# Optimization experiments

Measured on AMD Instinct MI355X. Metric: run time of the kernel, lower is better.

Reference implementation:

```python
"""Hybrid bidirectional encoder trunk, DEPTH consecutive layers.

Each layer: sandwich RMSNorm -> ONE combined input projection whose columns are
partitioned among four parallel head groups (A: differential attention, B: multi-head
latent attention, C: GQA with qk-RMSNorm and 2-D axial rotary, D: LongNet dilated
sliding-window attention) -> head-group outputs concatenated -> ONE output projection
-> post RMSNorm -> residual add; then sandwich-normed dense SwiGLU FFN. A T5 relative
position bias table (32 buckets, one column per head of A and D) is shared by all layers.
All mixers are bidirectional.

Inputs: x (BATCH, SEQ, D_MODEL) float32; per-layer weights stacked on a leading DEPTH axis.
Output: (BATCH, SEQ, D_MODEL).
"""
import math
import jax
import jax.numpy as jnp
from jax import lax
import numpy as np

D_MODEL = 2048
BATCH = 1
SEQ = 16384
DEPTH = 4

HEAD_DIM = 128
HEADS_PER_MIXER = D_MODEL // HEAD_DIM // 4
D_MIX = 4 * HEADS_PER_MIXER * HEAD_DIM
Q_BLOCK = 128
GRID_W = 64
NORM_EPS = 1e-6
ROPE_THETA = 10000.0

A_HEADS = HEADS_PER_MIXER
A_HALF = HEAD_DIM // 2
B_HEADS = HEADS_PER_MIXER
B_Q_RANK = 512
B_KV_RANK = 256
B_NOPE = 128
B_ROPE = 64
B_V = HEAD_DIM
C_HEADS = HEADS_PER_MIXER
C_KV_HEADS = C_HEADS // 2
D_HEADS = HEADS_PER_MIXER
D_PATTERNS = ((128, 1), (512, 4), (2048, 16))
D_PAD = max(w // 2 for w, _ in D_PATTERNS)

REL_BUCKETS = 32
REL_MAX_DIST = 1024
REL_HEADS = A_HEADS + D_HEADS

FFN_HIDDEN = -(-(8 * D_MODEL) // (3 * 256)) * 256

A_W = A_HEADS * HEAD_DIM
C_QW = C_HEADS * HEAD_DIM
C_KVW = C_KV_HEADS * HEAD_DIM
D_W = D_HEADS * HEAD_DIM
IN_SIZES = (A_W, A_W, A_W, B_Q_RANK, B_KV_RANK, B_ROPE, C_QW, C_KVW, C_KVW, D_W, D_W, D_W)
IN_COLS = sum(IN_SIZES)
SPLIT_POINTS = tuple(sum(IN_SIZES[:i + 1]) for i in range(len(IN_SIZES) - 1))


def _rmsnorm(x, g):
    xf = x.astype(jnp.float32)
    y = xf * lax.rsqrt(jnp.mean(xf * xf, axis=-1, keepdims=True) + NORM_EPS)
    return (y * g.astype(jnp.float32)).astype(x.dtype)


def _rope_cos_sin(pos, dim):
    inv = ROPE_THETA ** (-jnp.arange(0, dim, 2, dtype=jnp.float32) / dim)
    ang = pos.astype(jnp.float32)[:, None] * inv[None, :]
    return jnp.cos(ang), jnp.sin(ang)


def _apply_rope(x, cos, sin):
    half = x.shape[-1] // 2
    x1 = x[..., :half].astype(jnp.float32)
    x2 = x[..., half:].astype(jnp.float32)
    c = cos[None, :, None, :]
    s = sin[None, :, None, :]
    return jnp.concatenate([x1 * c - x2 * s, x2 * c + x1 * s], axis=-1).astype(x.dtype)


def _axial_rope(x, cos_r, sin_r, cos_c, sin_c):
    half = x.shape[-1] // 2
    return jnp.concatenate([_apply_rope(x[..., :half], cos_r, sin_r),
                            _apply_rope(x[..., half:], cos_c, sin_c)], axis=-1)


def _t5_bucket(rel):
    half = REL_BUCKETS // 2
    max_exact = half // 2
    ret = jnp.where(rel > 0, half, 0)
    n = jnp.abs(rel)
    nf = jnp.maximum(n, max_exact).astype(jnp.float32)
    large = max_exact + (jnp.log(nf / max_exact) / math.log(REL_MAX_DIST / max_exact)
                         * (half - max_exact)).astype(jnp.int32)
    large = jnp.minimum(large, half - 1)
    return ret + jnp.where(n < max_exact, n, large)


def _blocked_attention(q, k, v):
    b, s, hq, dq = q.shape
    hk = k.shape[2]
    g = hq // hk
    nb = s // Q_BLOCK
    scale = dq ** -0.5
    qblocks = jnp.swapaxes(q.reshape(b, nb, Q_BLOCK, hk, g, dq), 0, 1)

    def block(qb):
        logits = jnp.einsum('bqhgd,bkhd->bhgqk', qb, k).astype(jnp.float32) * scale
        p = jax.nn.softmax(logits, axis=-1)
        return jnp.einsum('bhgqk,bkhd->bqhgd', p.astype(v.dtype), v)

    o = lax.map(block, qblocks)
    return jnp.swapaxes(o, 0, 1).reshape(b, s, hq, v.shape[-1])


def _diff_attention(q, k, v, lam, bias_table):
    b, s = q.shape[0], q.shape[1]
    nb = s // Q_BLOCK
    scale = A_HALF ** -0.5
    kpos = jnp.arange(s, dtype=jnp.int32)
    qblocks = jnp.swapaxes(q.reshape(b, nb, Q_BLOCK, A_HEADS, 2, A_HALF), 0, 1)
    starts = jnp.arange(nb, dtype=jnp.int32) * Q_BLOCK

    def block(args):
        qb, start = args
        qpos = start + jnp.arange(Q_BLOCK, dtype=jnp.int32)
        bias = bias_table[_t5_bucket(kpos[None, :] - qpos[:, None])].astype(jnp.float32)
        logits = jnp.einsum('bqhmd,bkhmd->bmhqk', qb, k).astype(jnp.float32) * scale
        logits = logits + jnp.transpose(bias, (2, 0, 1))[None, None]
        p = jax.nn.softmax(logits, axis=-1)
        w = p[:, 0] - lam * p[:, 1]
        return jnp.einsum('bhqk,bkhd->bqhd', w.astype(v.dtype), v)

    o = lax.map(block, (qblocks, starts))
    return jnp.swapaxes(o, 0, 1).reshape(b, s, A_HEADS, HEAD_DIM)


def _dilated_offsets():
    rows = []
    for w, r in D_PATTERNS:
        n = (w // 2) // r
        rows.append(np.arange(-n, n + 1, dtype=np.int32) * r)
    return jnp.asarray(np.stack(rows))


def _dilated_attention(q, k, v, bias_table):
    b, s, h, d = q.shape
    nb = s // Q_BLOCK
    scale = d ** -0.5
    offs = _dilated_offsets()
    bias = jnp.transpose(bias_table[_t5_bucket(offs)], (0, 2, 1)).astype(jnp.float32)
    pad = ((0, 0), (D_PAD, D_PAD), (0, 0), (0, 0))
    kp = jnp.pad(k, pad)
    vp = jnp.pad(v, pad)
    qblocks = jnp.swapaxes(q.reshape(b, nb, Q_BLOCK, h, d), 0, 1)
    starts = jnp.arange(nb, dtype=jnp.int32) * Q_BLOCK

    def block(args):
        qb, start = args
        qpos = start + jnp.arange(Q_BLOCK, dtype=jnp.int32)
        kpos = qpos[:, None, None] + offs[None]
        valid = (kpos >= 0) & (kpos < s)
        kg = kp[:, kpos + D_PAD]
        vg = vp[:, kpos + D_PAD]
        logits = jnp.einsum('bqhd,bqpjhd->bqphj', qb, kg).astype(jnp.float32) * scale + bias[None, None]
        logits = jnp.where(valid[None, :, :, None, :], logits, -jnp.inf)
        lse = jax.nn.logsumexp(logits, axis=-1)
        p = jnp.exp(logits - lse[..., None])
        o = jnp.einsum('bqphj,bqpjhd->bqphd', p.astype(v.dtype), vg)
        alpha = jax.nn.softmax(lse, axis=2)
        return jnp.einsum('bqph,bqphd->bqhd', alpha.astype(v.dtype), o)

    o = lax.map(block, (qblocks, starts))
    return jnp.swapaxes(o, 0, 1).reshape(b, s, h, d)


def setup_inputs(seed: int = 0) -> dict:
    key = jax.random.key(seed)
    ks = jax.random.split(key, 18)
    f32 = jnp.float32

    def nrm(k, shape, scale):
        return jax.random.normal(k, shape, f32) * scale

    def gain(k, shape):
        return 1.0 + 0.02 * jax.random.normal(k, shape, f32)

    return {
        'x': nrm(ks[0], (BATCH, SEQ, D_MODEL), 1.0),
        'rel_bias': nrm(ks[1], (REL_BUCKETS, REL_HEADS), 0.5),
        'norm_mix_pre': gain(ks[2], (DEPTH, D_MODEL)),
        'norm_mix_post': gain(ks[3], (DEPTH, D_MODEL)),
        'norm_ffn_pre': gain(ks[4], (DEPTH, D_MODEL)),
        'norm_ffn_post': gain(ks[5], (DEPTH, D_MODEL)),
        'w_in': nrm(ks[6], (DEPTH, D_MODEL, IN_COLS), D_MODEL ** -0.5),
        'diff_lambda': nrm(ks[7], (DEPTH, 4, A_HALF), 0.1),
        'diff_subln': gain(ks[8], (DEPTH, HEAD_DIM)),
        'mla_q_norm': gain(ks[9], (DEPTH, B_Q_RANK)),
        'mla_kv_norm': gain(ks[10], (DEPTH, B_KV_RANK)),
        'mla_w_uq': nrm(ks[11], (DEPTH, B_Q_RANK, B_HEADS * (B_NOPE + B_ROPE)), B_Q_RANK ** -0.5),
        'mla_w_ukv': nrm(ks[12], (DEPTH, B_KV_RANK, B_HEADS * (B_NOPE + B_V)), B_KV_RANK ** -0.5),
        'gqa_q_norm': gain(ks[13], (DEPTH, HEAD_DIM)),
        'gqa_k_norm': gain(ks[14], (DEPTH, HEAD_DIM)),
        'w_out': nrm(ks[15], (DEPTH, D_MIX, D_MODEL), D_MIX ** -0.5),
        'w_gate_up': nrm(ks[16], (DEPTH, D_MODEL, 2 * FFN_HIDDEN), D_MODEL ** -0.5),
        'w_down': nrm(ks[17], (DEPTH, FFN_HIDDEN, D_MODEL), FFN_HIDDEN ** -0.5),
    }


def reference(x, rel_bias, norm_mix_pre, norm_mix_post, norm_ffn_pre, norm_ffn_post, w_in,
              diff_lambda, diff_subln, mla_q_norm, mla_kv_norm, mla_w_uq, mla_w_ukv,
              gqa_q_norm, gqa_k_norm, w_out, w_gate_up, w_down):
    b, s, _ = x.shape
    rows = s // GRID_W
    pos = jnp.arange(s, dtype=jnp.int32)
    row_idx = jnp.repeat(jnp.arange(rows, dtype=jnp.int32), GRID_W)
    col_idx = pos % GRID_W
    cos_1d, sin_1d = _rope_cos_sin(pos, B_ROPE)
    cos_r, sin_r = _rope_cos_sin(row_idx, HEAD_DIM // 2)
    cos_c, sin_c = _rope_cos_sin(col_idx, HEAD_DIM // 2)
    bias_a = rel_bias[:, :A_HEADS]
    bias_d = rel_bias[:, A_HEADS:]

    for l in range(DEPTH):
        h = _rmsnorm(x, norm_mix_pre[l])
        (a_q, a_k, a_v, b_cq, b_ckv, b_kpe, c_q, c_k, c_v, d_q, d_k, d_v) = jnp.split(
            h @ w_in[l], SPLIT_POINTS, axis=-1)

        lam_init = 0.8 - 0.6 * math.exp(-0.3 * l)
        lv = diff_lambda[l].astype(jnp.float32)
        lam = jnp.exp(jnp.sum(lv[0] * lv[1])) - jnp.exp(jnp.sum(lv[2] * lv[3])) + lam_init
        o_a = _diff_attention(a_q.reshape(b, s, A_HEADS, 2, A_HALF),
                              a_k.reshape(b, s, A_HEADS, 2, A_HALF),
                              a_v.reshape(b, s, A_HEADS, HEAD_DIM), lam, bias_a)
        o_a = _rmsnorm(o_a, diff_subln[l]) * (1.0 - lam_init)

        q_b = (_rmsnorm(b_cq, mla_q_norm[l]) @ mla_w_uq[l]).reshape(b, s, B_HEADS, B_NOPE + B_ROPE)
        kv_b = (_rmsnorm(b_ckv, mla_kv_norm[l]) @ mla_w_ukv[l]).reshape(b, s, B_HEADS, B_NOPE + B_V)
        q_b = jnp.concatenate([q_b[..., :B_NOPE], _apply_rope(q_b[..., B_NOPE:], cos_1d, sin_1d)], axis=-1)
        k_pe = jnp.broadcast_to(_apply_rope(b_kpe[:, :, None, :], cos_1d, sin_1d), (b, s, B_HEADS, B_ROPE))
        k_b = jnp.concatenate([kv_b[..., :B_NOPE], k_pe], axis=-1)
        o_b = _blocked_attention(q_b, k_b, kv_b[..., B_NOPE:])

        q_c = _axial_rope(_rmsnorm(c_q.reshape(b, s, C_HEADS, HEAD_DIM), gqa_q_norm[l]), cos_r, sin_r, cos_c, sin_c)
        k_c = _axial_rope(_rmsnorm(c_k.reshape(b, s, C_KV_HEADS, HEAD_DIM), gqa_k_norm[l]), cos_r, sin_r, cos_c, sin_c)
        o_c = _blocked_attention(q_c, k_c, c_v.reshape(b, s, C_KV_HEADS, HEAD_DIM))

        o_d = _dilated_attention(d_q.reshape(b, s, D_HEADS, HEAD_DIM),
                                 d_k.reshape(b, s, D_HEADS, HEAD_DIM),
                                 d_v.reshape(b, s, D_HEADS, HEAD_DIM), bias_d)

        mix = jnp.concatenate([o_a, o_b, o_c, o_d], axis=2).reshape(b, s, D_MIX)
        x = x + _rmsnorm(mix @ w_out[l], norm_mix_post[l])

        h = _rmsnorm(x, norm_ffn_pre[l])
        gate, up = jnp.split(h @ w_gate_up[l], 2, axis=-1)
        x = x + _rmsnorm((jax.nn.silu(gate) * up) @ w_down[l], norm_ffn_post[l])
    return x
```

## Files before the change

### kernel.hip

```cpp
#include <hip/hip_runtime.h>
#include <hip/hip_cooperative_groups.h>
#include <cstdio>
#include <cstdint>
namespace cg = cooperative_groups;

#ifndef MK_MULTI
#define MK_MULTI 0
#endif
#ifndef MK_PHMASK
#define MK_PHMASK 0xFFFFF
#endif
#define PHON(k) constexpr (((MK_PHMASK) >> (k)) & 1)
#ifndef MK_DUP_GEMM
#define MK_DUP_GEMM 1
#endif
#ifndef MK_DUP_ATT
#define MK_DUP_ATT 1
#endif

typedef unsigned short bf16_t;
typedef short bf16x8 __attribute__((ext_vector_type(8)));
typedef short s16x4 __attribute__((ext_vector_type(4)));
typedef float f32x2 __attribute__((ext_vector_type(2)));
typedef float f32x4 __attribute__((ext_vector_type(4)));
typedef float f32x16 __attribute__((ext_vector_type(16)));
typedef unsigned u32x2 __attribute__((ext_vector_type(2)));
typedef unsigned u32x4 __attribute__((ext_vector_type(4)));
#define LAS __attribute__((address_space(3)))

constexpr int S = 16384, DM = 2048, DEPTH = 4, NPROJ = 4928, LDP = 5120, FF = 5632, NGU = 2 * FF;
constexpr float EPS = 1e-6f;
constexpr int C_AQ = 0, C_AK = 512, C_AV = 1024, C_BCQ = 1536, C_BCKV = 2048, C_BKPE = 2304, C_CQ = 2368, C_CK = 2880, C_CV = 3136, C_DQ = 3392, C_DK = 3904, C_DV = 4416;
constexpr int TOFF = 1408, TBLN = 2824;

constexpr size_t MiB = 1u << 20;
constexpr size_t WS_PAR = 0, WS_TBLA = 1 * MiB, WS_TBLD = 1 * MiB + 65536, WS_COS = 2 * MiB, WS_SIN = 4 * MiB;
constexpr size_t WS_BAR = 6 * MiB, WS_BAR_BYTES = 16384;
constexpr size_t WS_W = 8 * MiB, LW = 96 * MiB;
constexpr size_t W_IN = 0, W_UQ = 20 * MiB, W_UKV = 21 * MiB, W_OUT = 22 * MiB, W_GU = 30 * MiB, W_D = 74 * MiB;
constexpr size_t WS_H = 392 * MiB, WS_PROJ = 456 * MiB, WS_CQN = 616 * MiB, WS_CKVN = 632 * MiB, WS_KPE = 640 * MiB, WS_QC = 642 * MiB, WS_KC = 658 * MiB;
constexpr size_t WS_QB = 666 * MiB, WS_KVB = 690 * MiB, WS_MIX = 722 * MiB, WS_Y = 786 * MiB, WS_HID = 914 * MiB, WS_TMP = 1090 * MiB, WS_END = 1122 * MiB;

constexpr int LDS_ST_OFF = 163840 - 16;
constexpr int LDS_BYTES = 163840;

__device__ __forceinline__ float bf2f(unsigned short b) { return __uint_as_float(((unsigned)b) << 16); }
__device__ __forceinline__ unsigned f2bf(float f) { unsigned u = __float_as_uint(f); return (u + 0x7fffu + ((u >> 16) & 1u)) >> 16; }
__device__ __forceinline__ unsigned pk2(float lo, float hi) { return f2bf(lo) | (f2bf(hi) << 16); }
__device__ __forceinline__ unsigned cvt_pk_bf16(float lo, float hi) { unsigned r; asm volatile("v_cvt_pk_bf16_f32 %0, %1, %2" : "=v"(r) : "v"(lo), "v"(hi)); return r; }
__device__ __forceinline__ int lane_id_v() { int l; asm volatile("v_mbcnt_lo_u32_b32 %0, -1, 0\n\tv_mbcnt_hi_u32_b32 %0, -1, %0" : "=v"(l)); return l; }
template <int M> __device__ __forceinline__ float swz_xor(float v) { return __int_as_float(__builtin_amdgcn_ds_swizzle(__float_as_int(v), (M << 10) | 0x1f)); }
__device__ __forceinline__ float wave_sum(float v) {
    v += swz_xor<1>(v); v += swz_xor<2>(v); v += swz_xor<4>(v); v += swz_xor<8>(v); v += swz_xor<16>(v);
    auto rr = __builtin_amdgcn_permlane32_swap(__float_as_uint(v), __float_as_uint(v), false, false);
    return __uint_as_float(rr[0]) + __uint_as_float(rr[1]);
}

namespace pg8 {
constexpr int BM = 256, BK = 64, HALF = 128, HTB = HALF * BK * 2, STAGE_BYTES = 8 * HTB, NXCD = 8, WGM = 8;
__host__ __device__ __forceinline__ int lds_byte(int r, int c) { const int st = (r >> 4) * 2 + (c >> 5), rr = r & 15, cc = c & 31, ob = rr * 64 + cc * 2; return st * 1024 + (ob ^ (((ob >> 9) & 1) << 5)); }
__host__ __device__ __forceinline__ void stage_rc(int b, int& R, int& C) { const int st = b / 1024, sb = b % 1024, swz = sb ^ (((sb >> 9) & 1) << 5); R = (st >> 1) * 16 + swz / 64; C = (st & 1) * 32 + (swz % 64) / 2; }
__host__ __device__ __forceinline__ int perm32(int rho) { const int n = rho >> 4, i = rho & 15; return 8 * (i >> 2) + 4 * n + (i & 3); }

struct Unit { int pm, pn; };
struct Gemm { const bf16_t* A; const bf16_t* Bt; int M, N, K; };

struct StaticOrder {
    int nM, nN, nwg, G, c;
    __host__ __device__ void init(int M, int N, int G_, int c_) { nM = M / BM; nN = N / BM; nwg = nM * nN; G = G_; c = c_; }
    __host__ __device__ bool next(int i, Unit& u) const {
        const long L = (long)i * G + c; if (L >= nwg) return false;
        int wgid = (int)L; { const int q = nwg / NXCD, r = nwg % NXCD, xcd = wgid % NXCD, off = wgid / NXCD; wgid = (xcd < r ? xcd * (q + 1) : r * (q + 1) + (xcd - r) * q) + off; }
        const int nig = WGM * nN, gid = wgid / nig, fm = gid * WGM, gsz = (nM - fm) < WGM ? (nM - fm) : WGM;
        u.pm = fm + ((wgid % nig) % gsz); u.pn = (wgid % nig) / gsz; return true;
    }
    __device__ __forceinline__ void a_ready(const Unit&) const {}
    __device__ __forceinline__ void done(const Unit&) const {}
};

struct EpiBf16 {
    static constexpr bool PERM = true, AFTER_DRAIN = false;
    bf16_t* O; int ldc;
    __device__ __forceinline__ void operator()(const f32x4 (&acc)[2][2][4][2], const Unit& u, int wr, int wc, int fr, int fq) const {
        const int row0 = u.pm * BM + wr * 64 + fr; const int col0 = u.pn * BM + wc * 32 + 8 * fq;
#pragma unroll
        for (int ai = 0; ai < 2; ++ai)
#pragma unroll
            for (int m = 0; m < 4; ++m) { bf16_t* rowp = O + (size_t)(row0 + ai * HALF + m * 16) * ldc + col0;
#pragma unroll
                for (int bj = 0; bj < 2; ++bj) { const f32x4 v0 = acc[ai][bj][m][0], v1 = acc[ai][bj][m][1];
                    u32x4 w; w.x = cvt_pk_bf16(v0[0], v0[1]); w.y = cvt_pk_bf16(v0[2], v0[3]); w.z = cvt_pk_bf16(v1[0], v1[1]); w.w = cvt_pk_bf16(v1[2], v1[3]);
                    *(u32x4*)(rowp + bj * HALF) = w; } }
    }
};
struct EpiF32 {
    static constexpr bool PERM = false, AFTER_DRAIN = false;
    float* O; int ldc;
    __device__ __forceinline__ void operator()(const f32x4 (&acc)[2][2][4][2], const Unit& u, int wr, int wc, int fr, int fq) const {
        const int row0 = u.pm * BM + wr * 64 + fr; const int col0 = u.pn * BM + wc * 32 + 4 * fq;
#pragma unroll
        for (int ai = 0; ai < 2; ++ai)
#pragma unroll
            for (int m = 0; m < 4; ++m) { float* rowp = O + (size_t)(row0 + ai * HALF + m * 16) * ldc + col0;
#pragma unroll
                for (int bj = 0; bj < 2; ++bj)
#pragma unroll
                    for (int n = 0; n < 2; ++n) *(f32x4*)(rowp + bj * HALF + n * 16) = acc[ai][bj][m][n]; }
    }
};
__device__ __forceinline__ float silu_mul(float g, float u) {
    const float e = __builtin_amdgcn_exp2f(-g * 1.4426950408889634f);
    return g * __builtin_amdgcn_rcpf(1.0f + e) * u;
}
struct EpiSwiGLU {
    static constexpr bool PERM = true, AFTER_DRAIN = false;
    bf16_t* O; int ldc;
    __device__ __forceinline__ void operator()(const f32x4 (&acc)[2][2][4][2], const Unit& u, int wr, int wc, int fr, int fq) const {
        const int row0 = u.pm * BM + wr * 64 + fr; const int col0 = u.pn * HALF + wc * 32 + 8 * fq;
#pragma unroll
        for (int ai = 0; ai < 2; ++ai)
#pragma unroll
            for (int m = 0; m < 4; ++m) { bf16_t* rowp = O + (size_t)(row0 + ai * HALF + m * 16) * ldc + col0;
                const f32x4 g0 = acc[ai][0][m][0], g1 = acc[ai][0][m][1], u0 = acc[ai][1][m][0], u1 = acc[ai][1][m][1];
                u32x4 w; w.x = cvt_pk_bf16(silu_mul(g0[0], u0[0]), silu_mul(g0[1], u0[1])); w.y = cvt_pk_bf16(silu_mul(g0[2], u0[2]), silu_mul(g0[3], u0[3]));
                w.z = cvt_pk_bf16(silu_mul(g1[0], u1[0]), silu_mul(g1[1], u1[1])); w.w = cvt_pk_bf16(silu_mul(g1[2], u1[2]), silu_mul(g1[3], u1[3]));
                *(u32x4*)rowp = w; }
    }
};

template <class Epi, class Sched, bool ALIGN_EPI = false, bool SP2 = false>
__device__ __forceinline__ void gemm_phase(LAS unsigned char* lds, const Gemm g, const Sched& S, const Epi& E, const int wave0) {
    int tid_ = wave0 * 64 + lane_id_v();
    const int tid = tid_, wid = __builtin_amdgcn_readfirstlane(tid >> 6), lane = tid & 63, wr = wid >> 2, wc = wid & 3, fr = lane & 15, fq = lane >> 4;
    int K_ = g.K; asm volatile("" : "+s"(K_));
    const int K = K_, nt = K / BK;
    unsigned voffA[2], voffB[2];
#pragma unroll
    for (int i = 0; i < 2; ++i) { int R, C; stage_rc(tid * 16 + i * 8192, R, C); const int Rb = Epi::PERM ? ((R & ~31) + perm32(R & 31)) : R;
        voffA[i] = (unsigned)(R * K + C) * 2u; voffB[i] = (unsigned)(Rb * K + C) * 2u; }
    const size_t kstep = (size_t)(BK * 2);
    const size_t hstep = (size_t)HALF * K * 2;
    const size_t tstep = 2 * hstep;
    const unsigned ldsw = (unsigned)wid * 1024u;
    const int aoff = lds_byte(wr * 64 + fr, fq * 8), boff = lds_byte(wc * 32 + fr, fq * 8);
#define PG8_SA(b, h) (((b) * 2 + (h)) * HTB)
#define PG8_SB(b, h) ((4 + (b) * 2 + (h)) * HTB)
#define PG8_STAGE(bufoff, gbase, voff) do { _Pragma("unroll") for (int _i = 0; _i < 2; ++_i) \
        __builtin_amdgcn_global_load_lds((const unsigned*)((const char*)(gbase) + (voff)[_i]), (LAS unsigned*)(lds + (bufoff) + ldsw + _i * 8192), 16, 0, 0); } while (0)
#define PG8_LDA(dst, b, h) do { _Pragma("unroll") for (int m = 0; m < 4; ++m) _Pragma("unroll") for (int k = 0; k < 2; ++k) dst[m][k] = *(const LAS bf16x8*)(lds + PG8_SA(b, h) + aoff + m * 2048 + k * 1024); } while (0)
#define PG8_LDB(dst, b, h) do { _Pragma("unroll") for (int n = 0; n < 2; ++n) _Pragma("unroll") for (int k = 0; k < 2; ++k) dst[n][k] = *(const LAS bf16x8*)(lds + PG8_SB(b, h) + boff + n * 2048 + k * 1024); } while (0)
#define PG8_MMA(ai, bj, At, Bt) do { __builtin_amdgcn_s_setprio(1); _Pragma("unroll") for (int m = 0; m < 4; ++m) _Pragma("unroll") for (int n = 0; n < 2; ++n) _Pragma("unroll") for (int k = 0; k < 2; ++k) \
        acc[ai][bj][m][n] = __builtin_amdgcn_mfma_f32_16x16x32_bf16(Bt[n][k], At[m][k], acc[ai][bj][m][n], 0, 0, 0); __builtin_amdgcn_s_setprio(0); } while (0)
#define PG8_WAIT_V(n) asm volatile("s_waitcnt vmcnt(" #n ")" ::: "memory")
#define PG8_WAIT_L(n) asm volatile("s_waitcnt lgkmcnt(" #n ")" ::: "memory")
#define PG8_BAR __builtin_amdgcn_s_barrier()
#define PG8_SCHED __builtin_amdgcn_sched_barrier(0)
    Unit cur, nxt; int ui = 0;
    if (!S.next(0, cur)) return;
    f32x4 acc[2][2][4][2];
#pragma unroll
    for (int a = 0; a < 2; ++a)
#pragma unroll
        for (int b = 0; b < 2; ++b)
#pragma unroll
            for (int m = 0; m < 4; ++m)
#pragma unroll
                for (int n = 0; n < 2; ++n) acc[a][b][m][n] = (f32x4){0.f, 0.f, 0.f, 0.f};
    bf16x8 At[4][2], B0[2][2], B1[2][2];
    const char* cA = (const char*)g.A + (size_t)cur.pm * tstep; const char* cB = (const char*)g.Bt + (size_t)cur.pn * tstep;
    S.a_ready(cur);
    if constexpr (SP2) {
        PG8_STAGE(PG8_SB(0, 0), cB, voffB); PG8_STAGE(PG8_SB(0, 1), cB + hstep, voffB); PG8_STAGE(PG8_SA(0, 0), cA, voffA); PG8_STAGE(PG8_SA(0, 1), cA + hstep, voffA);
        if (wr == 1) PG8_BAR;
        PG8_WAIT_V(2); PG8_BAR;
        PG8_STAGE(PG8_SB(1, 0), cB + kstep, voffB); PG8_STAGE(PG8_SA(1, 0), cA + kstep, voffA); PG8_STAGE(PG8_SB(1, 1), cB + hstep + kstep, voffB);
        PG8_WAIT_V(6); PG8_BAR;
    } else {
        PG8_STAGE(PG8_SB(0, 0), cB, voffB); PG8_STAGE(PG8_SA(0, 0), cA, voffA); PG8_STAGE(PG8_SB(0, 1), cB + hstep, voffB); PG8_STAGE(PG8_SA(0, 1), cA + hstep, voffA);
        if (wr == 1) PG8_BAR;
        PG8_WAIT_V(4); PG8_BAR;
        PG8_STAGE(PG8_SB(1, 0), cB + kstep, voffB); PG8_STAGE(PG8_SA(1, 0), cA + kstep, voffA); PG8_STAGE(PG8_SB(1, 1), cB + hstep + kstep, voffB);
        PG8_WAIT_V(6); PG8_BAR;
    }
    for (;;) {
        const bool has_next = S.next(ui + 1, nxt);
        const char* nA = has_next ? (const char*)g.A + (size_t)nxt.pm * tstep : cA; const char* nB = has_next ? (const char*)g.Bt + (size_t)nxt.pn * tstep : cB;
        for (int t = 0; t < nt; t += 2) {
            const bool last = (t == nt - 2);
            const char* a1 = cA + (size_t)(t + 1) * kstep;
            const char* a2 = last ? nA : cA + (size_t)(t + 2) * kstep; const char* b2 = last ? nB : cB + (size_t)(t + 2) * kstep;
            const char* a3 = a2 + kstep; const char* b3 = b2 + kstep;
            if (last && has_next) S.a_ready(nxt);
            if constexpr (SP2) {
            PG8_LDB(B0, 0, 0); PG8_LDB(B1, 0, 1); PG8_SCHED; PG8_LDA(At, 0, 0); PG8_STAGE(PG8_SA(1, 1), a1 + hstep, voffA);
            PG8_WAIT_V(8); PG8_WAIT_L(0); PG8_BAR; PG8_MMA(0, 0, At, B0); PG8_MMA(0, 1, At, B1); PG8_BAR; PG8_SCHED;
            PG8_LDA(At, 0, 1); PG8_STAGE(PG8_SB(0, 0), b2, voffB); PG8_STAGE(PG8_SB(0, 1), b2 + hstep, voffB); PG8_STAGE(PG8_SA(0, 0), a2, voffA);
            PG8_WAIT_V(8); PG8_WAIT_L(0); PG8_BAR; PG8_MMA(1, 0, At, B0); PG8_MMA(1, 1, At, B1); PG8_BAR; PG8_SCHED;
            PG8_LDB(B0, 1, 0); PG8_LDB(B1, 1, 1); PG8_SCHED; PG8_LDA(At, 1, 0); PG8_STAGE(PG8_SA(0, 1), a2 + hstep, voffA);
            PG8_WAIT_V(8); PG8_WAIT_L(0); PG8_BAR; PG8_MMA(0, 0, At, B0); PG8_MMA(0, 1, At, B1); PG8_BAR; PG8_SCHED;
            PG8_LDA(At, 1, 1); PG8_STAGE(PG8_SB(1, 0), b3, voffB); PG8_STAGE(PG8_SB(1, 1), b3 + hstep, voffB); PG8_STAGE(PG8_SA(1, 0), a3, voffA);
            PG8_WAIT_V(8); PG8_WAIT_L(0); PG8_BAR; PG8_MMA(1, 0, At, B0); PG8_MMA(1, 1, At, B1); PG8_BAR; PG8_SCHED;
            } else {
            PG8_LDB(B0, 0, 0); PG8_SCHED; PG8_LDA(At, 0, 0); PG8_STAGE(PG8_SA(1, 1), a1 + hstep, voffA);
            PG8_WAIT_L(8); PG8_BAR; PG8_WAIT_L(0); PG8_MMA(0, 0, At, B0); PG8_BAR; PG8_SCHED;
            PG8_LDB(B1, 0, 1); PG8_STAGE(PG8_SB(0, 0), b2, voffB);
            PG8_BAR; PG8_WAIT_L(0); PG8_MMA(0, 1, At, B1); PG8_BAR;
            PG8_LDA(At, 0, 1); PG8_STAGE(PG8_SA(0, 0), a2, voffA);
            PG8_BAR; PG8_WAIT_L(0); PG8_MMA(1, 0, At, B0); PG8_BAR; PG8_SCHED;
            PG8_STAGE(PG8_SB(0, 1), b2 + hstep, voffB);
            PG8_WAIT_V(6); PG8_BAR; PG8_MMA(1, 1, At, B1); PG8_BAR;
            PG8_LDB(B0, 1, 0); PG8_SCHED; PG8_LDA(At, 1, 0); PG8_STAGE(PG8_SA(0, 1), a2 + hstep, voffA);
            PG8_WAIT_L(8); PG8_BAR; PG8_WAIT_L(0); PG8_MMA(0, 0, At, B0); PG8_BAR; PG8_SCHED;
            PG8_LDB(B1, 1, 1); PG8_STAGE(PG8_SB(1, 0), b3, voffB);
            PG8_BAR; PG8_WAIT_L(0); PG8_MMA(0, 1, At, B1); PG8_BAR;
            PG8_LDA(At, 1, 1); PG8_STAGE(PG8_SA(1, 0), a3, voffA);
            PG8_BAR; PG8_WAIT_L(0); PG8_MMA(1, 0, At, B0); PG8_BAR; PG8_SCHED;
            PG8_STAGE(PG8_SB(1, 1), b3 + hstep, voffB);
            PG8_WAIT_V(6); PG8_BAR; PG8_MMA(1, 1, At, B1); PG8_BAR;
            }
        }
        if constexpr (ALIGN_EPI) { if (wr == 0) PG8_BAR; }
        if constexpr (!Epi::AFTER_DRAIN) { E(acc, cur, wr, wc, fr, fq); S.done(cur); }
        if (!has_next) break;
#pragma unroll
        for (int a = 0; a < 2; ++a)
#pragma unroll
            for (int b = 0; b < 2; ++b)
#pragma unroll
                for (int m = 0; m < 4; ++m)
#pragma unroll
                    for (int n = 0; n < 2; ++n) acc[a][b][m][n] = (f32x4){0.f, 0.f, 0.f, 0.f};
        cur = nxt; cA = nA; cB = nB; ++ui;
        if constexpr (ALIGN_EPI) { if (wr == 1) PG8_BAR; }
    }
    PG8_WAIT_V(0);
    if constexpr (!ALIGN_EPI) { if (wr == 0) PG8_BAR; }
    PG8_BAR;
#undef PG8_SA
#undef PG8_SB
#undef PG8_STAGE
#undef PG8_LDA
#undef PG8_LDB
#undef PG8_MMA
#undef PG8_WAIT_V
#undef PG8_WAIT_L
#undef PG8_BAR
#undef PG8_SCHED
}
}

namespace att {
constexpr int NW = 8, QBLK = 32, KVBLK = 64;
constexpr int SHM_V = KVBLK * 128 * 2;
#define SBAR() __builtin_amdgcn_sched_barrier(0)
__device__ __forceinline__ int crow(int r, int hi) { return (r & 3) + 8 * (r >> 2) + 4 * hi; }
__device__ __forceinline__ unsigned cvtpk(float lo, float hi) { unsigned r; asm volatile("v_cvt_pk_bf16_f32 %0, %1, %2" : "=v"(r) : "v"(lo), "v"(hi)); return r; }

constexpr float THR2 = 8.0f * 1.4426950408889634f;
template <bool FIRST>
__device__ __forceinline__ void partialSM(f32x16& p0, f32x16& p1, float& mC, float& alpha) {
  float mx_[4] = {p0[0], p0[1], p0[2], p0[3]};
#pragma unroll
  for (int r = 4; r < 16; ++r) mx_[r & 3] = fmaxf(mx_[r & 3], p0[r]);
#pragma unroll
  for (int r = 0; r < 16; ++r) mx_[r & 3] = fmaxf(mx_[r & 3], p1[r]);
  float pmax = fmaxf(fmaxf(mx_[0], mx_[1]), fmaxf(mx_[2], mx_[3]));
  { auto rr = __builtin_amdgcn_permlane32_swap(__float_as_uint(pmax), __float_as_uint(pmax), false, false);
    pmax = fmaxf(__uint_as_float(rr[0]), __uint_as_float(rr[1])); }
  if (!FIRST && __builtin_expect(__all(pmax <= THR2), 1)) { alpha = 1.f; }
  else { const float delta = FIRST ? fmaxf(pmax, -200.f) : fmaxf(pmax, 0.f); alpha = FIRST ? 1.f : __builtin_amdgcn_exp2f(-delta); mC += delta;
#pragma unroll
    for (int r = 0; r < 16; ++r) p0[r] -= delta;
#pragma unroll
    for (int r = 0; r < 16; ++r) p1[r] -= delta; }
#pragma unroll
  for (int r = 0; r < 16; ++r) p0[r] = __builtin_amdgcn_exp2f(p0[r]);
}
__device__ __forceinline__ void finishSM(f32x16& p0, f32x16& p1, float alpha, float& l_reg, bf16x8& pa0, bf16x8& pa1, bf16x8& pa2, bf16x8& pa3) {
#pragma unroll
  for (int r = 0; r < 16; ++r) p1[r] = __builtin_amdgcn_exp2f(p1[r]);
  float sm_[4] = {p0[0], p0[1], p0[2], p0[3]};
#pragma unroll
  for (int r = 4; r < 16; ++r) sm_[r & 3] += p0[r];
#pragma unroll
  for (int r = 0; r < 16; ++r) sm_[r & 3] += p1[r];
  float ps = (sm_[0] + sm_[1]) + (sm_[2] + sm_[3]);
  { auto rr = __builtin_amdgcn_permlane32_swap(__float_as_uint(ps), __float_as_uint(ps), false, false);
    ps = __uint_as_float(rr[0]) + __uint_as_float(rr[1]); }
  l_reg = l_reg * alpha + ps;
#define PK4(P, BASE, OUT) do { unsigned a0 = cvtpk(P[BASE + 0], P[BASE + 1]), a1 = cvtpk(P[BASE + 2], P[BASE + 3]);   \
    unsigned b0 = cvtpk(P[BASE + 4], P[BASE + 5]), b1 = cvtpk(P[BASE + 6], P[BASE + 7]);                              \
    auto r0 = __builtin_amdgcn_permlane32_swap(a0, b0, false, false); auto r1 = __builtin_amdgcn_permlane32_swap(a1, b1, false, false); \
    u32x4 w = {r0[0], r1[0], r0[1], r1[1]}; OUT = *reinterpret_cast<bf16x8*>(&w); } while (0)
  PK4(p0, 0, pa0); PK4(p0, 8, pa1); PK4(p1, 0, pa2); PK4(p1, 8, pa3);
#undef PK4
}
template <int NDQ, int NQL>
__device__ __forceinline__ void qkt(f32x16& p0, f32x16& p1, const f32x16& negm, const char* Ks, const bf16x8* qr, const char* qls, int r32, int hi) {
  constexpr int ROWB = NDQ * 32, NQR = NDQ - NQL, SWM = (NDQ == 8) ? 15 : 7;
#pragma unroll
  for (int d0 = 0; d0 < NDQ; ++d0) { const int cb = (d0 * 16 + hi * 8) * 2;
    bf16x8 b0 = *reinterpret_cast<const bf16x8*>(Ks + r32 * ROWB + (cb ^ ((r32 & SWM) << 4)));
    bf16x8 b1 = *reinterpret_cast<const bf16x8*>(Ks + (32 + r32) * ROWB + (cb ^ ((r32 & SWM) << 4)));
    bf16x8 q;
    if constexpr (NQL > 0) { if (d0 < NQR) q = qr[d0 < NQR ? d0 : 0]; else q = *reinterpret_cast<const bf16x8*>(qls + (d0 - NQR) * 1024); }
    else q = qr[d0];
    if (d0 == 0) { p0 = __builtin_amdgcn_mfma_f32_32x32x16_bf16(b0, q, negm, 0, 0, 0); p1 = __builtin_amdgcn_mfma_f32_32x32x16_bf16(b1, q, negm, 0, 0, 0); }
    else { p0 = __builtin_amdgcn_mfma_f32_32x32x16_bf16(b0, q, p0, 0, 0, 0); p1 = __builtin_amdgcn_mfma_f32_32x32x16_bf16(b1, q, p1, 0, 0, 0); } }
}
__device__ __forceinline__ int v_st(int k, int c) { const int kk = (k & ~0xC) | ((k & 4) << 1) | ((k & 8) >> 1); return ((kk >> 3) * 4 + (c >> 5)) * 512 + ((kk & 7) * 32 + (c & 31)) * 2; }
__device__ __forceinline__ int v_rd_base(int lane) { return ((lane & 3) << 3) | (((lane >> 2) & 3) << 6) | (((lane >> 4) & 1) << 5) | (((lane >> 5) & 1) << 8); }
constexpr int v_rd_off(int d0, int ks, int half) { return d0 * 512 + ks * 4096 + half * 2048; }
template <int OFF> __device__ __forceinline__ s16x4 tr_read(int vb) {
  s16x4 r; asm volatile("ds_read_b64_tr_b16 %0, %1 offset:%2" : "=&v"(r) : "v"(vb), "i"(OFF) : "memory"); return r;
}
template <int D0> __device__ __forceinline__ void pv_one(f32x16& od, int vb, bf16x8 pa0, bf16x8 pa1, bf16x8 pa2, bf16x8 pa3) {
  const s16x4 l0 = tr_read<v_rd_off(D0, 0, 0)>(vb), h0 = tr_read<v_rd_off(D0, 0, 1)>(vb), l1 = tr_read<v_rd_off(D0, 1, 0)>(vb), h1 = tr_read<v_rd_off(D0, 1, 1)>(vb);
  const s16x4 l2 = tr_read<v_rd_off(D0, 2, 0)>(vb), h2 = tr_read<v_rd_off(D0, 2, 1)>(vb), l3 = tr_read<v_rd_off(D0, 3, 0)>(vb), h3 = tr_read<v_rd_off(D0, 3, 1)>(vb);
  asm volatile("s_waitcnt lgkmcnt(0)" ::: "memory"); SBAR();
#define PK(L, H) (bf16x8){L[0], L[1], L[2], L[3], H[0], H[1], H[2], H[3]}
  od = __builtin_amdgcn_mfma_f32_32x32x16_bf16(pa0, PK(l0, h0), od, 0, 0, 0);
  od = __builtin_amdgcn_mfma_f32_32x32x16_bf16(pa1, PK(l1, h1), od, 0, 0, 0);
  od = __builtin_amdgcn_mfma_f32_32x32x16_bf16(pa2, PK(l2, h2), od, 0, 0, 0);
  od = __builtin_amdgcn_mfma_f32_32x32x16_bf16(pa3, PK(l3, h3), od, 0, 0, 0);
#undef PK
}
__device__ __forceinline__ void pv_d0(f32x16* o, int vb, bf16x8 pa0, bf16x8 pa1, bf16x8 pa2, bf16x8 pa3) {
#define PK(L, H) (bf16x8){L[0], L[1], L[2], L[3], H[0], H[1], H[2], H[3]}
  const s16x4 l0 = tr_read<v_rd_off(0, 0, 0)>(vb), h0 = tr_read<v_rd_off(0, 0, 1)>(vb);
  const s16x4 l1 = tr_read<v_rd_off(0, 1, 0)>(vb), h1 = tr_read<v_rd_off(0, 1, 1)>(vb);
  const s16x4 l2 = tr_read<v_rd_off(0, 2, 0)>(vb), h2 = tr_read<v_rd_off(0, 2, 1)>(vb);
  const s16x4 l3 = tr_read<v_rd_off(0, 3, 0)>(vb), h3 = tr_read<v_rd_off(0, 3, 1)>(vb);
  const s16x4 l4 = tr_read<v_rd_off(1, 0, 0)>(vb), h4 = tr_read<v_rd_off(1, 0, 1)>(vb);
  asm volatile("s_waitcnt lgkmcnt(8)" ::: "memory"); SBAR();
  o[0] = __builtin_amdgcn_mfma_f32_32x32x16_bf16(pa0, PK(l0, h0), o[0], 0, 0, 0);
  const s16x4 l5 = tr_read<v_rd_off(1, 1, 0)>(vb), h5 = tr_read<v_rd_off(1, 1, 1)>(vb);
  asm volatile("s_waitcnt lgkmcnt(8)" ::: "memory"); SBAR();
  o[0] = __builtin_amdgcn_mfma_f32_32x32x16_bf16(pa1, PK(l1, h1), o[0], 0, 0, 0);
  const s16x4 l6 = tr_read<v_rd_off(1, 2, 0)>(vb), h6 = tr_read<v_rd_off(1, 2, 1)>(vb);
  asm volatile("s_waitcnt lgkmcnt(8)" ::: "memory"); SBAR();
  o[0] = __builtin_amdgcn_mfma_f32_32x32x16_bf16(pa2, PK(l2, h2), o[0], 0, 0, 0);
  const s16x4 l7 = tr_read<v_rd_off(1, 3, 0)>(vb), h7 = tr_read<v_rd_off(1, 3, 1)>(vb);
  asm volatile("s_waitcnt lgkmcnt(8)" ::: "memory"); SBAR();
  o[0] = __builtin_amdgcn_mfma_f32_32x32x16_bf16(pa3, PK(l3, h3), o[0], 0, 0, 0);
  const s16x4 l8 = tr_read<v_rd_off(2, 0, 0)>(vb), h8 = tr_read<v_rd_off(2, 0, 1)>(vb);
  asm volatile("s_waitcnt lgkmcnt(8)" ::: "memory"); SBAR();
  o[1] = __builtin_amdgcn_mfma_f32_32x32x16_bf16(pa0, PK(l4, h4), o[1], 0, 0, 0);
  const s16x4 l9 = tr_read<v_rd_off(2, 1, 0)>(vb), h9 = tr_read<v_rd_off(2, 1, 1)>(vb);
  asm volatile("s_waitcnt lgkmcnt(8)" ::: "memory"); SBAR();
  o[1] = __builtin_amdgcn_mfma_f32_32x32x16_bf16(pa1, PK(l5, h5), o[1], 0, 0, 0);
  const s16x4 l10 = tr_read<v_rd_off(2, 2, 0)>(vb), h10 = tr_read<v_rd_off(2, 2, 1)>(vb);
  asm volatile("s_waitcnt lgkmcnt(8)" ::: "memory"); SBAR();
  o[1] = __builtin_amdgcn_mfma_f32_32x32x16_bf16(pa2, PK(l6, h6), o[1], 0, 0, 0);
  const s16x4 l11 = tr_read<v_rd_off(2, 3, 0)>(vb), h11 = tr_read<v_rd_off(2, 3, 1)>(vb);
  asm volatile("s_waitcnt lgkmcnt(8)" ::: "memory"); SBAR();
  o[1] = __builtin_amdgcn_mfma_f32_32x32x16_bf16(pa3, PK(l7, h7), o[1], 0, 0, 0);
  const s16x4 l12 = tr_read<v_rd_off(3, 0, 0)>(vb), h12 = tr_read<v_rd_off(3, 0, 1)>(vb);
  asm volatile("s_waitcnt lgkmcnt(8)" ::: "memory"); SBAR();
  o[2] = __builtin_amdgcn_mfma_f32_32x32x16_bf16(pa0, PK(l8, h8), o[2], 0, 0, 0);
  const s16x4 l13 = tr_read<v_rd_off(3, 1, 0)>(vb), h13 = tr_read<v_rd_off(3, 1, 1)>(vb);
  asm volatile("s_waitcnt lgkmcnt(8)" ::: "memory"); SBAR();
  o[2] = __builtin_amdgcn_mfma_f32_32x32x16_bf16(pa1, PK(l9, h9), o[2], 0, 0, 0);
  const s16x4 l14 = tr_read<v_rd_off(3, 2, 0)>(vb), h14 = tr_read<v_rd_off(3, 2, 1)>(vb);
  asm volatile("s_waitcnt lgkmcnt(8)" ::: "memory"); SBAR();
  o[2] = __builtin_amdgcn_mfma_f32_32x32x16_bf16(pa2, PK(l10, h10), o[2], 0, 0, 0);
  const s16x4 l15 = tr_read<v_rd_off(3, 3, 0)>(vb), h15 = tr_read<v_rd_off(3, 3, 1)>(vb);
  asm volatile("s_waitcnt lgkmcnt(8)" ::: "memory"); SBAR();
  o[2] = __builtin_amdgcn_mfma_f32_32x32x16_bf16(pa3, PK(l11, h11), o[2], 0, 0, 0);
  asm volatile("s_waitcnt lgkmcnt(6)" ::: "memory"); SBAR();
  o[3] = __builtin_amdgcn_mfma_f32_32x32x16_bf16(pa0, PK(l12, h12), o[3], 0, 0, 0);
  asm volatile("s_waitcnt lgkmcnt(4)" ::: "memory"); SBAR();
  o[3] = __builtin_amdgcn_mfma_f32_32x32x16_bf16(pa1, PK(l13, h13), o[3], 0, 0, 0);
  asm volatile("s_waitcnt lgkmcnt(2)" ::: "memory"); SBAR();
  o[3] = __builtin_amdgcn_mfma_f32_32x32x16_bf16(pa2, PK(l14, h14), o[3], 0, 0, 0);
  asm volatile("s_waitcnt lgkmcnt(0)" ::: "memory"); SBAR();
  o[3] = __builtin_amdgcn_mfma_f32_32x32x16_bf16(pa3, PK(l15, h15), o[3], 0, 0, 0);
#undef PK
}

constexpr int LDS_K_OFF = 2 * SHM_V, LDS_WS_OFF = LDS_K_OFF + 2 * 12 * 2048, LDS_TBL_OFF = LDS_WS_OFF + NW * 64 * 4, LDS_Q_OFF = LDS_TBL_OFF + ((TBLN * 4 + 15) / 16) * 16;
static_assert(LDS_Q_OFF + NW * 8192 <= 163840, "attention LDS map");

template <int NDQ, int BIAS, int EPI, int SDEPTH, int NQL = 0, int ROPEQ = 0>
__device__ __forceinline__ void attn_unit(const bf16_t* __restrict__ Qb, int ldq, const bf16_t* __restrict__ Kh, int ldk, const bf16_t* __restrict__ K2, int ldk2,
                                          const bf16_t* __restrict__ Vh, int ldv, int kbeg, int nkeys, int q0, const float* __restrict__ tblg, float cb_lo, float cb_hi,
                                          bf16_t* __restrict__ Obf, int ldo, float* __restrict__ tmp, float lam, const float* __restrict__ subln, float post, char* lds, const int wave0, const float* __restrict__ cosp = nullptr, const float* __restrict__ sinp = nullptr) {
  constexpr int ROWB = NDQ * 32, SHM_K = 64 * ROWB;
  int tid_ = wave0 * 64 + lane_id_v();
  const int tid = tid_, wid = tid >> 6, lane = tid & 63, r32 = lane & 31, hi = lane >> 5;
  char* V_lds = lds; char* K_lds = lds + LDS_K_OFF;
  float* ws = (float*)(lds + LDS_WS_OFF) + wid * 64; float* li_l = ws; float* al_l = ws + 32;
  float* tbl_l = (float*)(lds + LDS_TBL_OFF);
  __syncthreads();
  if constexpr (BIAS) { for (int i = tid; i < TBLN; i += 512) tbl_l[i] = tblg[i]; }
  float mC = 0.f, l_reg = 0, nm_cur = 0.f; f32x16 o[4] = {}; f32x16 negm = {}; bf16x8 qr[NDQ - NQL];
  const bf16_t* Qw = Qb + (long)(wid * QBLK + r32) * ldq + hi * 8;
  char* qls = lds + LDS_Q_OFF + wid * 8192 + lane * 16;
#pragma unroll
  for (int d0 = 0; d0 < NDQ - NQL; ++d0) qr[d0] = *reinterpret_cast<const bf16x8*>(Qw + d0 * 16);
  if constexpr (ROPEQ) {
    static_assert(NDQ == 12 && NQL >= 4, "ROPEQ: MLA layout");
#pragma unroll
    for (int d0 = NDQ - NQL; d0 < 8; ++d0) *reinterpret_cast<bf16x8*>(qls + (d0 - (NDQ - NQL)) * 1024) = *reinterpret_cast<const bf16x8*>(Qw + d0 * 16);
    const int qrow = q0 + wid * QBLK + r32;
#pragma unroll
    for (int pr = 0; pr < 2; ++pr) {
      const bf16x8 xa = *reinterpret_cast<const bf16x8*>(Qw + (8 + pr) * 16), xb = *reinterpret_cast<const bf16x8*>(Qw + (10 + pr) * 16);
      const float* cp = cosp + (size_t)qrow * 32 + pr * 16 + hi * 8; const float* sp = sinp + (size_t)qrow * 32 + pr * 16 + hi * 8;
      const f32x4 c0 = *(const f32x4*)cp, c1 = *(const f32x4*)(cp + 4), s0 = *(const f32x4*)sp, s1 = *(const f32x4*)(sp + 4);
      float ya[8], yb[8];
#pragma unroll
      for (int t = 0; t < 8; ++t) { const float x1 = bf2f((unsigned short)xa[t]), x2 = bf2f((unsigned short)xb[t]); const float c = t < 4 ? c0[t & 3] : c1[t & 3], sn = t < 4 ? s0[t & 3] : s1[t & 3];
        ya[t] = x1 * c - x2 * sn; yb[t] = x2 * c + x1 * sn; }
      u32x4 wa = {pk2(ya[0], ya[1]), pk2(ya[2], ya[3]), pk2(ya[4], ya[5]), pk2(ya[6], ya[7])}, wb = {pk2(yb[0], yb[1]), pk2(yb[2], yb[3]), pk2(yb[4], yb[5]), pk2(yb[6], yb[7])};
      *reinterpret_cast<u32x4*>(qls + (8 + pr - (NDQ - NQL)) * 1024) = wa; *reinterpret_cast<u32x4*>(qls + (10 + pr - (NDQ - NQL)) * 1024) = wb; }
  } else {
#pragma unroll
  for (int d0 = NDQ - NQL; d0 < NDQ; ++d0) *reinterpret_cast<bf16x8*>(qls + (d0 - (NDQ - NQL)) * 1024) = *reinterpret_cast<const bf16x8*>(Qw + d0 * 16);
  }
  const int sr = tid >> 4, sc = (tid & 15) * 8, vst0 = v_st(sr, sc), vst1 = v_st(32 + sr, sc);
  const int sr8 = tid >> 3, sc8 = (tid & 7) * 8;
  const int vb0 = (int)(uintptr_t)V_lds + v_rd_base(lane);
  const int qlane = q0 + wid * QBLK + r32;
  struct { bf16x8 vs0, vs1, ks0, ks1, ks2; } sr_[SDEPTH];
  constexpr int SWM = (NDQ == 8) ? 15 : 7;
#define KSWZ(row, colB) ((row) * ROWB + ((colB) ^ (((row) & SWM) << 4)))
#define SLOAD(i, k0) do { sr_[i].vs0 = *reinterpret_cast<const bf16x8*>(&Vh[(long)((k0) + sr) * ldv + sc]); sr_[i].vs1 = *reinterpret_cast<const bf16x8*>(&Vh[(long)((k0) + 32 + sr) * ldv + sc]); \
    if constexpr (NDQ == 4) { sr_[i].ks0 = *reinterpret_cast<const bf16x8*>(&Kh[(long)((k0) + sr8) * ldk + sc8]); } \
    else { sr_[i].ks0 = *reinterpret_cast<const bf16x8*>(&Kh[(long)((k0) + sr) * ldk + sc]); sr_[i].ks1 = *reinterpret_cast<const bf16x8*>(&Kh[(long)((k0) + 32 + sr) * ldk + sc]); \
      if constexpr (NDQ == 12) { sr_[i].ks2 = *reinterpret_cast<const bf16x8*>(&K2[(long)((k0) + sr8) * ldk2 + sc8]); } } } while (0)
#define SWRITE(b, i) do { *(bf16x8*)(V_lds + (b) * SHM_V + vst0) = sr_[i].vs0; *(bf16x8*)(V_lds + (b) * SHM_V + vst1) = sr_[i].vs1; \
    if constexpr (NDQ == 4) { *(bf16x8*)(K_lds + (b) * SHM_K + KSWZ(sr8, sc8 * 2)) = sr_[i].ks0; } \
    else { *(bf16x8*)(K_lds + (b) * SHM_K + KSWZ(sr, sc * 2)) = sr_[i].ks0; *(bf16x8*)(K_lds + (b) * SHM_K + KSWZ(32 + sr, sc * 2)) = sr_[i].ks1; \
      if constexpr (NDQ == 12) { *(bf16x8*)(K_lds + (b) * SHM_K + KSWZ(sr8, 256 + sc8 * 2)) = sr_[i].ks2; } } } while (0)
#define SWAIT() do { if constexpr (SDEPTH == 2) { if constexpr (NDQ == 4) asm volatile("s_waitcnt vmcnt(3)" ::: "memory"); else if constexpr (NDQ == 8) asm volatile("s_waitcnt vmcnt(4)" ::: "memory"); else asm volatile("s_waitcnt vmcnt(5)" ::: "memory"); } \
    else asm volatile("s_waitcnt vmcnt(0)" ::: "memory"); } while (0)
#define RESC(a) do { if (__any((a) < 1.f)) { if (hi == 0) al_l[r32] = (a); asm volatile("s_waitcnt lgkmcnt(0)" ::: "memory"); \
    _Pragma("unroll") for (int d = 0; d < 4; ++d) _Pragma("unroll") for (int r = 0; r < 16; ++r) o[d][r] *= al_l[crow(r, hi)]; } } while (0)
#define BIASADD(P0, P1, kt0) do { if constexpr (BIAS) { const int dlo_ = (kt0) - q0 - 255, dhi_ = (kt0) + 63 - q0; \
    if (!(dlo_ >= 1024) && !(dhi_ <= -1024)) { const float* tb_ = tbl_l + ((kt0) - qlane + TOFF + 4 * hi); \
      _Pragma("unroll") for (int r = 0; r < 16; ++r) { P0[r] += tb_[(r & 3) + 8 * (r >> 2)]; P1[r] += tb_[32 + (r & 3) + 8 * (r >> 2)]; } } } } while (0)
#define NEGM_UPD(kt0) do { float nmj_ = -mC; if constexpr (BIAS) { const int dlo_ = (kt0) - q0 - 255, dhi_ = (kt0) + 63 - q0; if (dlo_ >= 1024) nmj_ += cb_hi; else if (dhi_ <= -1024) nmj_ += cb_lo; } \
    if (__any(nmj_ != nm_cur)) { nm_cur = nmj_; _Pragma("unroll") for (int r = 0; r < 16; ++r) negm[r] = nmj_; } } while (0)
  f32x16 pA0, pA1, pB0, pB1; float alA, alB; bf16x8 pa0, pa1, pa2, pa3; const int NT = nkeys / KVBLK;
  constexpr int SE = 0, SO = SDEPTH - 1;
  SLOAD(SE, kbeg); asm volatile("s_waitcnt vmcnt(0)" ::: "memory"); SWRITE(0, SE); __syncthreads();
  NEGM_UPD(kbeg); qkt<NDQ, NQL>(pA0, pA1, negm, K_lds, qr, qls, r32, hi); BIASADD(pA0, pA1, kbeg); partialSM<true>(pA0, pA1, mC, alA);
  SLOAD(SO, kbeg + KVBLK); if constexpr (SDEPTH == 2) { if (2 < NT) SLOAD(SE, kbeg + 2 * KVBLK); }
  SWAIT(); SWRITE(1, SO); __syncthreads();
  for (int j = 1; j + 1 < NT; j += 2) {
    NEGM_UPD(kbeg + j * KVBLK); SBAR(); qkt<NDQ, NQL>(pB0, pB1, negm, K_lds + SHM_K, qr, qls, r32, hi);
    finishSM(pA0, pA1, alA, l_reg, pa0, pa1, pa2, pa3); SBAR();
    SLOAD(SO, kbeg + (j + SDEPTH) * KVBLK); SBAR();
    pv_d0(o, vb0, pa0, pa1, pa2, pa3); BIASADD(pB0, pB1, kbeg + j * KVBLK); partialSM<false>(pB0, pB1, mC, alB);
    __syncthreads(); SWAIT(); SWRITE(0, SE);
    RESC(alB); __syncthreads();
    NEGM_UPD(kbeg + (j + 1) * KVBLK); SBAR(); qkt<NDQ, NQL>(pA0, pA1, negm, K_lds, qr, qls, r32, hi);
    finishSM(pB0, pB1, alB, l_reg, pa0, pa1, pa2, pa3); SBAR();
    if (SDEPTH == 1 || j + 3 < NT) SLOAD(SE, kbeg + (j + 1 + SDEPTH) * KVBLK); SBAR();
    pv_d0(o, vb0 + (int)SHM_V, pa0, pa1, pa2, pa3); BIASADD(pA0, pA1, kbeg + (j + 1) * KVBLK); partialSM<false>(pA0, pA1, mC, alA);
    __syncthreads(); SWAIT(); SWRITE(1, SO);
    RESC(alA); __syncthreads();
  }
  NEGM_UPD(kbeg + (NT - 1) * KVBLK); SBAR(); qkt<NDQ, NQL>(pB0, pB1, negm, K_lds + SHM_K, qr, qls, r32, hi);
  finishSM(pA0, pA1, alA, l_reg, pa0, pa1, pa2, pa3); SBAR();
  pv_d0(o, vb0, pa0, pa1, pa2, pa3); BIASADD(pB0, pB1, kbeg + (NT - 1) * KVBLK); partialSM<false>(pB0, pB1, mC, alB);
  __syncthreads(); RESC(alB);
  finishSM(pB0, pB1, alB, l_reg, pa0, pa1, pa2, pa3); SBAR();
  pv_d0(o, vb0 + (int)SHM_V, pa0, pa1, pa2, pa3);
  if (hi == 0) li_l[r32] = l_reg; asm volatile("s_waitcnt lgkmcnt(0)" ::: "memory");
  float rli[16];
#pragma unroll
  for (int r = 0; r < 16; ++r) rli[r] = __builtin_amdgcn_rcpf(li_l[crow(r, hi)]);
  if constexpr (EPI == 0) {
    bf16_t* Ow = Obf + (long)(wid * QBLK) * ldo;
#pragma unroll
    for (int r = 0; r < 16; ++r) { const int orow = crow(r, hi);
#pragma unroll
      for (int d0 = 0; d0 < 4; ++d0) Ow[(long)orow * ldo + d0 * 32 + r32] = (bf16_t)f2bf(o[d0][r] * rli[r]); }
  } else if constexpr (EPI == 1) {
    float* Tw = tmp + (wid * QBLK) * 128;
#pragma unroll
    for (int r = 0; r < 16; ++r) { const int orow = crow(r, hi);
#pragma unroll
      for (int d0 = 0; d0 < 4; ++d0) Tw[orow * 128 + d0 * 32 + r32] = o[d0][r] * rli[r]; }
  } else {
    const float* Tw = tmp + (wid * QBLK) * 128; bf16_t* Ow = Obf + (long)(wid * QBLK) * ldo;
    float sg[4];
#pragma unroll
    for (int d0 = 0; d0 < 4; ++d0) sg[d0] = subln[d0 * 32 + r32] * post;
#pragma unroll
    for (int r = 0; r < 16; ++r) { const int orow = crow(r, hi); float v[4]; float ss = 0.f;
#pragma unroll
      for (int d0 = 0; d0 < 4; ++d0) { v[d0] = Tw[orow * 128 + d0 * 32 + r32] - lam * (o[d0][r] * rli[r]); ss += v[d0] * v[d0]; }
      ss += swz_xor<1>(ss); ss += swz_xor<2>(ss); ss += swz_xor<4>(ss); ss += swz_xor<8>(ss); ss += swz_xor<16>(ss);
      const float rs = rsqrtf(ss * (1.0f / 128.0f) + EPS);
#pragma unroll
      for (int d0 = 0; d0 < 4; ++d0) Ow[(long)orow * ldo + d0 * 32 + r32] = (bf16_t)f2bf(v[d0] * rs * sg[d0]); }
  }
#undef KSWZ
#undef SLOAD
#undef SWRITE
#undef SWAIT
#undef RESC
#undef BIASADD
#undef NEGM_UPD
}

template <int M>
__device__ __forceinline__ void qkt_map(f32x16& p0, f32x16& p1, const char* Ks, const char* qls, int r32, int hi) {
  p0 = f32x16{}; p1 = f32x16{};
#pragma unroll
  for (int d0 = 0; d0 < 4; ++d0) { const int cb = (M * 64 + d0 * 16 + hi * 8) * 2;
    bf16x8 b0 = *reinterpret_cast<const bf16x8*>(Ks + r32 * 256 + (cb ^ ((r32 & 15) << 4)));
    bf16x8 b1 = *reinterpret_cast<const bf16x8*>(Ks + (32 + r32) * 256 + (cb ^ ((r32 & 15) << 4)));
    bf16x8 q = *reinterpret_cast<const bf16x8*>(qls + (M * 4 + d0) * 1024);
    p0 = __builtin_amdgcn_mfma_f32_32x32x16_bf16(b0, q, p0, 0, 0, 0);
    p1 = __builtin_amdgcn_mfma_f32_32x32x16_bf16(b1, q, p1, 0, 0, 0);
    if (d0 == 1) SBAR(); }
}
__device__ __forceinline__ void softmax_tile(f32x16& p0, f32x16& p1, float& m, float& l, float& alpha, float cb, bf16x8& pa0, bf16x8& pa1, bf16x8& pa2, bf16x8& pa3) {
  float mx_[4] = {p0[0], p0[1], p0[2], p0[3]};
#pragma unroll
  for (int r = 4; r < 16; ++r) mx_[r & 3] = fmaxf(mx_[r & 3], p0[r]);
#pragma unroll
  for (int r = 0; r < 16; ++r) mx_[r & 3] = fmaxf(mx_[r & 3], p1[r]);
  float pmax = fmaxf(fmaxf(mx_[0], mx_[1]), fmaxf(mx_[2], mx_[3]));
  { auto rr = __builtin_amdgcn_permlane32_swap(__float_as_uint(pmax), __float_as_uint(pmax), false, false);
    pmax = fmaxf(__uint_as_float(rr[0]), __uint_as_float(rr[1])); }
  pmax += cb;
  float mn;
  if (__builtin_expect(__all(pmax - m <= THR2), 1)) { mn = m; alpha = 1.f; }
  else { mn = fmaxf(m, pmax); alpha = __builtin_amdgcn_exp2f(m - mn); m = mn; }
  const float off = cb - mn;
#pragma unroll
  for (int r = 0; r < 16; ++r) p0[r] = __builtin_amdgcn_exp2f(p0[r] + off);
#pragma unroll
  for (int r = 0; r < 16; ++r) p1[r] = __builtin_amdgcn_exp2f(p1[r] + off);
  float sm_[4] = {p0[0], p0[1], p0[2], p0[3]};
#pragma unroll
  for (int r = 4; r < 16; ++r) sm_[r & 3] += p0[r];
#pragma unroll
  for (int r = 0; r < 16; ++r) sm_[r & 3] += p1[r];
  float ps = (sm_[0] + sm_[1]) + (sm_[2] + sm_[3]);
  { auto rr = __builtin_amdgcn_permlane32_swap(__float_as_uint(ps), __float_as_uint(ps), false, false);
    ps = __uint_as_float(rr[0]) + __uint_as_float(rr[1]); }
  l = l * alpha + ps;
#define PK4(P, BASE, OUT) do { unsigned a0 = cvtpk(P[BASE + 0], P[BASE + 1]), a1 = cvtpk(P[BASE + 2], P[BASE + 3]);   \
    unsigned b0 = cvtpk(P[BASE + 4], P[BASE + 5]), b1 = cvtpk(P[BASE + 6], P[BASE + 7]);                              \
    auto r0 = __builtin_amdgcn_permlane32_swap(a0, b0, false, false); auto r1 = __builtin_amdgcn_permlane32_swap(a1, b1, false, false); \
    u32x4 w = {r0[0], r1[0], r0[1], r1[1]}; OUT = *reinterpret_cast<bf16x8*>(&w); } while (0)
  PK4(p0, 0, pa0); PK4(p0, 8, pa1); PK4(p1, 0, pa2); PK4(p1, 8, pa3);
#undef PK4
}
template <int D0> __device__ __forceinline__ void pv2_one(f32x16& oa, f32x16& ob, int vb, bf16x8 pa0, bf16x8 pa1, bf16x8 pa2, bf16x8 pa3, bf16x8 pb0, bf16x8 pb1, bf16x8 pb2, bf16x8 pb3) {
  const s16x4 l0 = tr_read<v_rd_off(D0, 0, 0)>(vb), h0 = tr_read<v_rd_off(D0, 0, 1)>(vb), l1 = tr_read<v_rd_off(D0, 1, 0)>(vb), h1 = tr_read<v_rd_off(D0, 1, 1)>(vb);
  const s16x4 l2 = tr_read<v_rd_off(D0, 2, 0)>(vb), h2 = tr_read<v_rd_off(D0, 2, 1)>(vb), l3 = tr_read<v_rd_off(D0, 3, 0)>(vb), h3 = tr_read<v_rd_off(D0, 3, 1)>(vb);
  asm volatile("s_waitcnt lgkmcnt(0)" ::: "memory"); SBAR();
#define PK(L, H) (bf16x8){L[0], L[1], L[2], L[3], H[0], H[1], H[2], H[3]}
  const bf16x8 v0 = PK(l0, h0), v1 = PK(l1, h1), v2 = PK(l2, h2), v3 = PK(l3, h3);
  oa = __builtin_amdgcn_mfma_f32_32x32x16_bf16(pa0, v0, oa, 0, 0, 0);
  ob = __builtin_amdgcn_mfma_f32_32x32x16_bf16(pb0, v0, ob, 0, 0, 0);
  oa = __builtin_amdgcn_mfma_f32_32x32x16_bf16(pa1, v1, oa, 0, 0, 0);
  ob = __builtin_amdgcn_mfma_f32_32x32x16_bf16(pb1, v1, ob, 0, 0, 0);
  oa = __builtin_amdgcn_mfma_f32_32x32x16_bf16(pa2, v2, oa, 0, 0, 0);
  ob = __builtin_amdgcn_mfma_f32_32x32x16_bf16(pb2, v2, ob, 0, 0, 0);
  oa = __builtin_amdgcn_mfma_f32_32x32x16_bf16(pa3, v3, oa, 0, 0, 0);
  ob = __builtin_amdgcn_mfma_f32_32x32x16_bf16(pb3, v3, ob, 0, 0, 0);
#undef PK
}
__device__ __forceinline__ void attn_unit_A2(const bf16_t* __restrict__ Qb, int ldq, const bf16_t* __restrict__ Kh, int ldk, const bf16_t* __restrict__ Vh, int ldv, int nkeys, int q0,
                                             const float* __restrict__ tblg, float cb_lo, float cb_hi, bf16_t* __restrict__ Obf, int ldo, float lam, const float* __restrict__ subln, float post, char* lds, const int wave0) {
  constexpr int ROWB = 256, SHM_K = 64 * ROWB;
  int tid_ = wave0 * 64 + lane_id_v();
  const int tid = tid_, wid = tid >> 6, lane = tid & 63, r32 = lane & 31, hi = lane >> 5;
  char* V_lds = lds; char* K_lds = lds + LDS_K_OFF;
  float* ws = (float*)(lds + LDS_WS_OFF) + wid * 64; float* sl0 = ws; float* sl1 = ws + 32;
  float* tbl_l = (float*)(lds + LDS_TBL_OFF);
  char* qls = lds + LDS_Q_OFF + wid * 8192 + lane * 16;
  __syncthreads();
  for (int i = tid; i < TBLN; i += 512) tbl_l[i] = tblg[i];
  { const bf16_t* Qw = Qb + (long)(wid * QBLK + r32) * ldq + hi * 8;
#pragma unroll
    for (int i = 0; i < 8; ++i) *reinterpret_cast<bf16x8*>(qls + i * 1024) = *reinterpret_cast<const bf16x8*>(Qw + i * 16); }
  float m0 = -1e30f, m1 = -1e30f, l0 = 0.f, l1 = 0.f; f32x16 oa[4] = {}, ob[4] = {};
  const int sr = tid >> 4, sc = (tid & 15) * 8, vst0 = v_st(sr, sc), vst1 = v_st(32 + sr, sc);
  const int vb0 = (int)(uintptr_t)V_lds + v_rd_base(lane);
  const int qlane = q0 + wid * QBLK + r32;
  bf16x8 vs0, vs1, ks0, ks1;
#define KSWZ(row, colB) ((row) * ROWB + ((colB) ^ (((row) & 15) << 4)))
#define SLOAD2(k0) do { vs0 = *reinterpret_cast<const bf16x8*>(&Vh[(long)((k0) + sr) * ldv + sc]); vs1 = *reinterpret_cast<const bf16x8*>(&Vh[(long)((k0) + 32 + sr) * ldv + sc]); \
    ks0 = *reinterpret_cast<const bf16x8*>(&Kh[(long)((k0) + sr) * ldk + sc]); ks1 = *reinterpret_cast<const bf16x8*>(&Kh[(long)((k0) + 32 + sr) * ldk + sc]); } while (0)
#define SWRITE2(b) do { *(bf16x8*)(V_lds + (b) * SHM_V + vst0) = vs0; *(bf16x8*)(V_lds + (b) * SHM_V + vst1) = vs1; \
    *(bf16x8*)(K_lds + (b) * SHM_K + KSWZ(sr, sc * 2)) = ks0; *(bf16x8*)(K_lds + (b) * SHM_K + KSWZ(32 + sr, sc * 2)) = ks1; } while (0)
#define RESC2(O, SL, a) do { if (__any((a) < 1.f)) { if (hi == 0) SL[r32] = (a); asm volatile("s_waitcnt lgkmcnt(0)" ::: "memory"); \
    _Pragma("unroll") for (int d = 0; d < 4; ++d) _Pragma("unroll") for (int r = 0; r < 16; ++r) O[d][r] *= SL[crow(r, hi)]; } } while (0)
  const int NT = nkeys / KVBLK;
  SLOAD2(0); asm volatile("s_waitcnt vmcnt(0)" ::: "memory"); SWRITE2(0); __syncthreads();
  for (int j = 0; j < NT; ++j) {
    const int b = j & 1, kt0 = j * KVBLK;
    const int dlo_ = kt0 - q0 - 255, dhi_ = kt0 + 63 - q0;
    float cb = 0.f; const bool nearb = !(dlo_ >= 1024) && !(dhi_ <= -1024);
    if (dlo_ >= 1024) cb = cb_hi; else if (dhi_ <= -1024) cb = cb_lo;
    const float* tb_ = tbl_l + (kt0 - qlane + TOFF + 4 * hi);
    f32x16 s0, s1; bf16x8 pa0, pa1, pa2, pa3; float al0, al1;
    const int vb = vb0 + b * (int)SHM_V;
    qkt_map<0>(s0, s1, K_lds + b * SHM_K, qls, r32, hi);
    SBAR();
    if (nearb) {
#pragma unroll
      for (int r = 0; r < 8; ++r) { s0[r] += tb_[(r & 3) + 8 * (r >> 2)]; s1[r] += tb_[32 + (r & 3) + 8 * (r >> 2)]; }
      SBAR();
#pragma unroll
      for (int r = 8; r < 16; ++r) { s0[r] += tb_[(r & 3) + 8 * (r >> 2)]; s1[r] += tb_[32 + (r & 3) + 8 * (r >> 2)]; } }
    SBAR();
    softmax_tile(s0, s1, m0, l0, al0, cb, pa0, pa1, pa2, pa3);
    RESC2(oa, sl0, al0);
    SBAR();
    pv_d0(oa, vb, pa0, pa1, pa2, pa3);
    SBAR();
    qkt_map<1>(s0, s1, K_lds + b * SHM_K, qls, r32, hi);
    SBAR();
    if (nearb) {
#pragma unroll
      for (int r = 0; r < 8; ++r) { s0[r] += tb_[(r & 3) + 8 * (r >> 2)]; s1[r] += tb_[32 + (r & 3) + 8 * (r >> 2)]; }
      SBAR();
#pragma unroll
      for (int r = 8; r < 16; ++r) { s0[r] += tb_[(r & 3) + 8 * (r >> 2)]; s1[r] += tb_[32 + (r & 3) + 8 * (r >> 2)]; } }
    SBAR();
    softmax_tile(s0, s1, m1, l1, al1, cb, pa0, pa1, pa2, pa3);
    RESC2(ob, sl1, al1);
    SBAR();
    if (j + 1 < NT) SLOAD2(kt0 + KVBLK);
    SBAR();
    pv_d0(ob, vb, pa0, pa1, pa2, pa3);
    if (j + 1 < NT) { asm volatile("s_waitcnt vmcnt(0)" ::: "memory"); SWRITE2(b ^ 1); }
    __syncthreads();
  }
  const int lane_e = lane_id_v(), r32e = lane_e & 31, hie = lane_e >> 5;
  if (hie == 0) { sl0[r32e] = l0; sl1[r32e] = l1; } asm volatile("s_waitcnt lgkmcnt(0)" ::: "memory");
  bf16_t* Ow = Obf + (long)(wid * QBLK) * ldo;
  float sg[4];
#pragma unroll
  for (int d0 = 0; d0 < 4; ++d0) sg[d0] = subln[d0 * 32 + r32e] * post;
#pragma unroll
  for (int r = 0; r < 16; ++r) { const int orow = crow(r, hie); const float ra = __builtin_amdgcn_rcpf(sl0[orow]), rb = lam * __builtin_amdgcn_rcpf(sl1[orow]); float v[4]; float ss = 0.f;
#pragma unroll
    for (int d0 = 0; d0 < 4; ++d0) { v[d0] = oa[d0][r] * ra - ob[d0][r] * rb; ss += v[d0] * v[d0]; }
    ss += swz_xor<1>(ss); ss += swz_xor<2>(ss); ss += swz_xor<4>(ss); ss += swz_xor<8>(ss); ss += swz_xor<16>(ss);
    const float rs = rsqrtf(ss * (1.0f / 128.0f) + EPS);
#pragma unroll
    for (int d0 = 0; d0 < 4; ++d0) Ow[(long)orow * ldo + d0 * 32 + r32e] = (bf16_t)f2bf(v[d0] * rs * sg[d0]); }
#undef KSWZ
#undef SLOAD2
#undef SWRITE2
#undef RESC2
}
}

__device__ __forceinline__ void transpose_item(const float* __restrict__ W, int K, int N, bf16_t* __restrict__ WT, int k0, int n0, int drow0, float wscale, LAS float* scr, int lane) {
    float tv[32];
#pragma unroll
    for (int i = 0; i < 32; ++i) { const int kk = 2 * i + (lane >> 5); tv[i] = W[(size_t)(k0 + kk) * N + n0 + (lane & 31)]; }
#pragma unroll
    for (int i = 0; i < 32; ++i) { const int kk = 2 * i + (lane >> 5); scr[kk * 33 + (lane & 31)] = tv[i] * wscale; }
    asm volatile("s_waitcnt lgkmcnt(0)" ::: "memory");
    const int c = lane & 7;
#pragma unroll
    for (int j = 0; j < 4; ++j) { const int n = (lane >> 3) + 8 * j; const LAS float* s = scr + (8 * c) * 33 + n;
        u32x4 o; o.x = pk2(s[0 * 33], s[1 * 33]); o.y = pk2(s[2 * 33], s[3 * 33]); o.z = pk2(s[4 * 33], s[5 * 33]); o.w = pk2(s[6 * 33], s[7 * 33]);
        *(u32x4*)(WT + (size_t)(drow0 + n) * K + k0 + 8 * c) = o; }
    asm volatile("s_waitcnt lgkmcnt(0)" ::: "memory");
}
constexpr float QS_A = 0.125f * 1.4426950408889634f, QS_B = 0.07216878364870322f * 1.4426950408889634f, QS_CD = 0.08838834764831845f * 1.4426950408889634f;
template <int MODE>
__device__ __forceinline__ void transpose_matrix(const float* __restrict__ W, int K, int N, bf16_t* __restrict__ WT, LAS float* scr, int lane, int gw, int NGW) {
    const int nblk = N / 32, nitems = (K / 64) * nblk;
    for (int it = gw; it < nitems; it += NGW) { const int kb = it / nblk, nb = it % nblk, n0 = 32 * nb; int drow0 = n0;
        if (MODE == 1) { const int c = n0 < FF ? n0 : n0 - FF; drow0 = 256 * (c / 128) + (c % 128) + (n0 < FF ? 0 : 128); }
        float wscale = 1.0f;
        if (MODE == 2) { if (n0 < C_AK) wscale = QS_A; else if (n0 >= C_DQ && n0 < C_DK) wscale = QS_CD; }
        if (MODE == 3) wscale = QS_B;
        transpose_item(W, K, N, WT, 64 * kb, n0, drow0, wscale, scr, lane); }
}
__device__ __forceinline__ int t5_bucket(int d) {
    const int ret = d > 0 ? 16 : 0; const int n = d < 0 ? -d : d;
    if (n < 8) return ret + n;
    const float v = logf((float)n / 8.0f) / 4.852030263919617f * 8.0f;
    int large = 8 + (int)v; if (large > 15) large = 15;
    return ret + large;
}
__device__ __forceinline__ void norm_row(const float* __restrict__ xrow, const float* __restrict__ g, bf16_t* __restrict__ hrow, int lane) {
    f32x4 v[8]; float ss = 0.f;
#pragma unroll
    for (int j = 0; j < 8; ++j) { v[j] = ((const f32x4*)xrow)[lane + 64 * j]; ss += (v[j].x * v[j].x + v[j].y * v[j].y) + (v[j].z * v[j].z + v[j].w * v[j].w); }
    const float rs = rsqrtf(wave_sum(ss) * (1.0f / DM) + EPS);
#pragma unroll
    for (int j = 0; j < 8; ++j) { const f32x4 gg = ((const f32x4*)g)[lane + 64 * j];
        u32x2 w; w.x = pk2(v[j].x * rs * gg.x, v[j].y * rs * gg.y); w.y = pk2(v[j].z * rs * gg.z, v[j].w * rs * gg.w); ((u32x2*)hrow)[lane + 64 * j] = w; }
}
template <int NR>
__device__ __forceinline__ void norm_add_rows(const bf16_t* __restrict__ Yb, const float* xi, float* xo, const float* __restrict__ gpost,
                                              const float* __restrict__ gpre, bf16_t* __restrict__ Hb, int row0, int rstride, int lane) {
    u32x2 yb[NR][8]; f32x4 v[NR][8];
#pragma unroll
    for (int q = 0; q < NR; ++q) { const size_t ro = (size_t)(row0 + q * rstride) * DM;
#pragma unroll
        for (int j = 0; j < 8; ++j) yb[q][j] = ((const u32x2*)(Yb + ro))[lane + 64 * j];
#pragma unroll
        for (int j = 0; j < 8; ++j) v[q][j] = ((const f32x4*)(xi + ro))[lane + 64 * j]; }
    f32x4 gp[8];
#pragma unroll
    for (int j = 0; j < 8; ++j) gp[j] = ((const f32x4*)gpost)[lane + 64 * j];
#pragma unroll
    for (int q = 0; q < NR; ++q) { const size_t ro = (size_t)(row0 + q * rstride) * DM;
        f32x4 y[8]; float ss = 0.f;
#pragma unroll
        for (int j = 0; j < 8; ++j) { y[j].x = __uint_as_float(yb[q][j].x << 16); y[j].y = __uint_as_float(yb[q][j].x & 0xffff0000u); y[j].z = __uint_as_float(yb[q][j].y << 16); y[j].w = __uint_as_float(yb[q][j].y & 0xffff0000u);
            ss += (y[j].x * y[j].x + y[j].y * y[j].y) + (y[j].z * y[j].z + y[j].w * y[j].w); }
        const float rs = rsqrtf(wave_sum(ss) * (1.0f / DM) + EPS);
        float ss2 = 0.f;
#pragma unroll
        for (int j = 0; j < 8; ++j) { v[q][j] = v[q][j] + y[j] * rs * gp[j]; ((f32x4*)(xo + ro))[lane + 64 * j] = v[q][j];
            ss2 += (v[q][j].x * v[q][j].x + v[q][j].y * v[q][j].y) + (v[q][j].z * v[q][j].z + v[q][j].w * v[q][j].w); }
        if (gpre) {
            const float rs2 = rsqrtf(wave_sum(ss2) * (1.0f / DM) + EPS);
#pragma unroll
            for (int j = 0; j < 8; ++j) { const f32x4 gg = ((const f32x4*)gpre)[lane + 64 * j];
                u32x2 w; w.x = pk2(v[q][j].x * rs2 * gg.x, v[q][j].y * rs2 * gg.y); w.y = pk2(v[q][j].z * rs2 * gg.z, v[q][j].w * rs2 * gg.w); ((u32x2*)(Hb + ro))[lane + 64 * j] = w; }
        }
    }
}

__device__ __forceinline__ void head_norm_axial(const bf16_t* __restrict__ src, bf16_t* __restrict__ dst, const float* __restrict__ g, const float* __restrict__ COS, const float* __restrict__ SIN, int row, int t, float oscale) {
    float v[8];
#pragma unroll
    for (int s = 0; s < 4; ++s) { const unsigned w = *(const unsigned*)(src + 32 * s + 2 * t); v[2 * s] = bf2f((unsigned short)(w & 0xffff)); v[2 * s + 1] = bf2f((unsigned short)(w >> 16)); }
    float ss = 0.f;
#pragma unroll
    for (int i = 0; i < 8; ++i) ss += v[i] * v[i];
    ss += swz_xor<1>(ss); ss += swz_xor<2>(ss); ss += swz_xor<4>(ss); ss += swz_xor<8>(ss);
    const float rs = rsqrtf(ss * (1.0f / 128.0f) + EPS);
#pragma unroll
    for (int s = 0; s < 4; ++s) { v[2 * s] *= rs * oscale * g[32 * s + 2 * t]; v[2 * s + 1] *= rs * oscale * g[32 * s + 2 * t + 1]; }
    const int pr = row >> 6, pc = row & 63;
    float o[8];
#pragma unroll
    for (int e = 0; e < 2; ++e) { const int i = 2 * t + e;
        { const float c = COS[pr * 32 + i], s = SIN[pr * 32 + i]; const float x1 = v[e], x2 = v[2 + e]; o[e] = x1 * c - x2 * s; o[2 + e] = x2 * c + x1 * s; }
        { const float c = COS[pc * 32 + i], s = SIN[pc * 32 + i]; const float x1 = v[4 + e], x2 = v[6 + e]; o[4 + e] = x1 * c - x2 * s; o[6 + e] = x2 * c + x1 * s; } }
#pragma unroll
    for (int s = 0; s < 4; ++s) *(unsigned*)(dst + 32 * s + 2 * t) = pk2(o[2 * s], o[2 * s + 1]);
}


#define XB_TMO      128
#define XB_XCNT(j)  (256  + 64 * (j))
#define XB_XSUB(j)  (1280 + 64 * (j))
#define XB_XGEN(j)  (2304 + 64 * (j))
#define XB_TOP      3328
#define XB_TOPGEN   3392
#define XCD_BAR_WORDS 3456
#define XB_SPIN_CAP (1u << 18)
__device__ __forceinline__ unsigned xb_ld(unsigned* p)              { return __hip_atomic_load(p, __ATOMIC_RELAXED, __HIP_MEMORY_SCOPE_AGENT); }
__device__ __forceinline__ unsigned xb_add(unsigned* p, unsigned v) { return __hip_atomic_fetch_add(p, v, __ATOMIC_RELAXED, __HIP_MEMORY_SCOPE_AGENT); }
__device__ __forceinline__ unsigned xb_xcc_id() { return (unsigned)__builtin_amdgcn_s_getreg((3 << 11) | 20) & 0xFu; }
#define XB_SPIN(cond, bar) do { unsigned _sp = 0; while (cond) { __builtin_amdgcn_s_sleep(1); \
    if ((++_sp & 255u) == 0u) { if (xb_ld(&(bar)[XB_TMO])) break; if (_sp > XB_SPIN_CAP) { atomicAdd(&(bar)[XB_TMO], 1u); break; } } } } while (0)
__device__ __forceinline__ void xcd_barrier_complete(unsigned* bar, unsigned x, unsigned& nloc, unsigned& nx) {
    const unsigned G = gridDim.x * gridDim.y * gridDim.z;
    unsigned sum, cnt, mine, sp = 0u;
    for (;;) {
        sum = 0u; cnt = 0u; mine = 0u;
#pragma unroll
        for (unsigned j = 0; j < 16; ++j) { const unsigned c = xb_ld(&bar[XB_XCNT(j)]); sum += c; cnt += (c > 0u) ? 1u : 0u; mine = (j == x) ? c : mine; }
        if (sum == G) break;
        __builtin_amdgcn_s_sleep(1);
        if ((++sp & 255u) == 0u) { if (xb_ld(&bar[XB_TMO])) break; if (sp > XB_SPIN_CAP) { atomicAdd(&bar[XB_TMO], 1u); break; } }
    }
    nloc = mine > 0u ? mine : 1u; nx = cnt > 0u ? cnt : 1u;
}
__device__ __forceinline__ void xcd_barrier(unsigned* bar, volatile LAS unsigned* st, bool leader) {
    asm volatile("s_waitcnt vmcnt(0)" ::: "memory");
    __syncthreads();
    if (leader) {
        const unsigned x = xb_xcc_id();
        __builtin_amdgcn_s_waitcnt(0);
        unsigned nloc = st[0], nx = st[1];
        if (nloc == 0u) { xcd_barrier_complete(bar, x, nloc, nx); st[0] = nloc; st[1] = nx; }
        const unsigned old = xb_add(&bar[XB_XSUB(x)], 1u);
        const unsigned gen = old / nloc;
        if (old + 1u == (gen + 1u) * nloc) {
            __builtin_amdgcn_fence(__ATOMIC_RELEASE, "agent");
            asm volatile("s_waitcnt vmcnt(0)" ::: "memory");
            const unsigned og = xb_add(&bar[XB_TOP], 1u);
            const unsigned tg = og / nx;
            if (og + 1u == (tg + 1u) * nx) xb_add(&bar[XB_TOPGEN], 1u);
            else XB_SPIN(xb_ld(&bar[XB_TOPGEN]) == tg, bar);
            __builtin_amdgcn_fence(__ATOMIC_ACQUIRE, "agent");
            xb_add(&bar[XB_XGEN(x)], 1u);
            asm volatile("s_waitcnt vmcnt(0)" ::: "memory");
        } else {
            XB_SPIN(xb_ld(&bar[XB_XGEN(x)]) == gen, bar);
            __builtin_amdgcn_fence(__ATOMIC_ACQUIRE, "agent");
            asm volatile("s_waitcnt vmcnt(0)" ::: "memory");
        }
    }
    __syncthreads();
}

struct Args { const float* in[18]; float* out; unsigned char* wsp; int ph_lo, ph_hi; };

__global__ void __launch_bounds__(512, 2) mega_fwd(Args args) {
    extern __shared__ __attribute__((aligned(16))) unsigned char lds[];
    const int G = gridDim.x, bid = blockIdx.x, NGW = G * 8;
    const int wave0 = __builtin_amdgcn_readfirstlane((int)threadIdx.x >> 6);
    typedef const __attribute__((address_space(4))) Args* KArgP;
    LAS unsigned char* ldsl = (LAS unsigned char*)lds;
#define x_in (kap->in[0])
#define rel_bias (kap->in[1])
#define norm_mix_pre (kap->in[2])
#define norm_mix_post (kap->in[3])
#define norm_ffn_pre (kap->in[4])
#define norm_ffn_post (kap->in[5])
#define w_in (kap->in[6])
#define diff_lambda (kap->in[7])
#define diff_subln (kap->in[8])
#define mla_q_norm (kap->in[9])
#define mla_kv_norm (kap->in[10])
#define mla_w_uq (kap->in[11])
#define mla_w_ukv (kap->in[12])
#define gqa_q_norm (kap->in[13])
#define gqa_k_norm (kap->in[14])
#define w_out (kap->in[15])
#define w_gate_up (kap->in[16])
#define w_down (kap->in[17])
#define xres (kap->out)
#define ws (kap->wsp)
#define PAR ((float*)(ws + WS_PAR))
#define TBLA ((float*)(ws + WS_TBLA))
#define TBLD ((float*)(ws + WS_TBLD))
#define COS ((float*)(ws + WS_COS))
#define SIN ((float*)(ws + WS_SIN))
#define H ((bf16_t*)(ws + WS_H))
#define PROJ ((bf16_t*)(ws + WS_PROJ))
#define CQN ((bf16_t*)(ws + WS_CQN))
#define CKVN ((bf16_t*)(ws + WS_CKVN))
#define KPE ((bf16_t*)(ws + WS_KPE))
#define QC ((bf16_t*)(ws + WS_QC))
#define KC ((bf16_t*)(ws + WS_KC))
#define QB ((bf16_t*)(ws + WS_QB))
#define KVB ((bf16_t*)(ws + WS_KVB))
#define MIX ((bf16_t*)(ws + WS_MIX))
#define Y ((bf16_t*)(ws + WS_Y))
#define HID ((bf16_t*)(ws + WS_HID))
#define TMP ((float*)(ws + WS_TMP))
#define wl (ws + WS_W + (size_t)l * LW)

    volatile LAS unsigned* bst = (volatile LAS unsigned*)(ldsl + LDS_ST_OFF);
    { const bool leader0 = (wave0 == 0) && (lane_id_v() == 0);
      if (leader0) { bst[0] = 0u; bst[1] = 0u; }
      __syncthreads();
      if (leader0 && !MK_MULTI) { KArgP kap0 = (KArgP)__builtin_amdgcn_kernarg_segment_ptr(); (void)xb_add(&((unsigned*)(kap0->wsp + WS_BAR))[XB_XCNT(xb_xcc_id())], 1u); } }
    const int lo = args.ph_lo, hi_ph = args.ph_hi; int ph = 0;
#define PH_BEGIN if (ph >= lo && ph < hi_ph) { KArgP kap = (KArgP)__builtin_amdgcn_kernarg_segment_ptr(); asm volatile("" : "+s"(kap)); \
    int tid_ = wave0 * 64 + lane_id_v(); const int tid = tid_, lane = tid & 63, wave = __builtin_amdgcn_readfirstlane(tid >> 6), gw = bid * 8 + wave; (void)lane; (void)gw;
#define PH_END } if (ph >= lo && ph + 1 < hi_ph) { if (ph == 0) { cg::this_grid().sync(); } else { KArgP kapb = (KArgP)__builtin_amdgcn_kernarg_segment_ptr(); asm volatile("" : "+s"(kapb)); \
      xcd_barrier((unsigned*)(kapb->wsp + WS_BAR), bst, (wave0 == 0) && (lane_id_v() == 0)); } } ++ph;

    PH_BEGIN
    if PHON(0) {
        LAS float* scr = (LAS float*)(ldsl + wave * 16384);
        for (int l = 0; l < DEPTH; ++l) {
            transpose_matrix<2>(w_in + (size_t)l * DM * NPROJ, DM, NPROJ, (bf16_t*)(wl + W_IN), scr, lane, gw, NGW);
            transpose_matrix<3>(mla_w_uq + (size_t)l * 512 * 768, 512, 768, (bf16_t*)(wl + W_UQ), scr, lane, gw, NGW);
            transpose_matrix<0>(mla_w_ukv + (size_t)l * 256 * 1024, 256, 1024, (bf16_t*)(wl + W_UKV), scr, lane, gw, NGW);
            transpose_matrix<0>(w_out + (size_t)l * DM * DM, DM, DM, (bf16_t*)(wl + W_OUT), scr, lane, gw, NGW);
            transpose_matrix<1>(w_gate_up + (size_t)l * DM * NGU, DM, NGU, (bf16_t*)(wl + W_GU), scr, lane, gw, NGW);
            transpose_matrix<0>(w_down + (size_t)l * FF * DM, FF, DM, (bf16_t*)(wl + W_D), scr, lane, gw, NGW);
            { u32x4* z = (u32x4*)((bf16_t*)(wl + W_IN) + (size_t)NPROJ * DM); const int n16 = (LDP - NPROJ) * DM * 2 / 16;
              for (int i = bid * 512 + tid; i < n16; i += G * 512) z[i] = (u32x4){0u, 0u, 0u, 0u}; }
        }
        const int gt = bid * 512 + tid, NT_ = G * 512;
        for (int i = gt; i < 4 * TBLN; i += NT_) { const int h = i / TBLN, d = (i % TBLN) - TOFF; const int b = t5_bucket(d);
            TBLA[i] = rel_bias[b * 8 + h] * 1.4426950408889634f;
            const int n = d < 0 ? -d : d; int mult = (n <= 64 ? 1 : 0) + (((n & 3) == 0 && n <= 256) ? 1 : 0) + (((n & 15) == 0 && n <= 1024) ? 1 : 0);
            TBLD[i] = mult ? (rel_bias[b * 8 + 4 + h] + logf((float)mult)) * 1.4426950408889634f : -1e30f; }
        for (int i = gt; i < S * 32; i += NT_) { const int pos = i >> 5, f = i & 31;
            const float inv = (float)pow(10000.0, -(double)(2 * f) / 64.0); const float ang = (float)pos * inv;
            COS[i] = (float)cos((double)ang); SIN[i] = (float)sin((double)ang); }
        if (bid == 0 && tid < DEPTH) { const float* lv = diff_lambda + tid * 256; float s1 = 0.f, s2 = 0.f;
            for (int i = 0; i < 64; ++i) { s1 += lv[i] * lv[64 + i]; s2 += lv[128 + i] * lv[192 + i]; }
            const float lam_init = 0.8f - 0.6f * expf(-0.3f * (float)tid);
            PAR[tid] = expf(s1) - expf(s2) + lam_init; PAR[4 + tid] = lam_init; }
        for (int row = gw; row < S; row += NGW) norm_row(x_in + (size_t)row * DM, norm_mix_pre, H + (size_t)row * DM, lane);
    }
    PH_END

    for (int l = 0; l < DEPTH; ++l) {
        PH_BEGIN
        if PHON(1) for (int rep_ = 0; rep_ < MK_DUP_GEMM; ++rep_) { pg8::Gemm g{H, (const bf16_t*)(wl + W_IN), S, LDP, DM}; pg8::StaticOrder So; So.init(S, LDP, G, bid);
          pg8::EpiBf16 E{PROJ, LDP};
          pg8::gemm_phase<pg8::EpiBf16, pg8::StaticOrder, true, true>(ldsl, g, So, E, wave0); }
        PH_END
        PH_BEGIN
        if PHON(2) for (int row = gw; row < S; row += NGW) {
            const bf16_t* pr = PROJ + (size_t)row * LDP;
            { const u32x4 raw = *(const u32x4*)(pr + C_BCQ + lane * 8); float v[8];
              v[0] = __uint_as_float(raw.x << 16); v[1] = __uint_as_float(raw.x & 0xffff0000u); v[2] = __uint_as_float(raw.y << 16); v[3] = __uint_as_float(raw.y & 0xffff0000u);
              v[4] = __uint_as_float(raw.z << 16); v[5] = __uint_as_float(raw.z & 0xffff0000u); v[6] = __uint_as_float(raw.w << 16); v[7] = __uint_as_float(raw.w & 0xffff0000u);
              float ss = 0.f;
#pragma unroll
              for (int i = 0; i < 8; ++i) ss += v[i] * v[i];
              const float rs = rsqrtf(wave_sum(ss) * (1.0f / 512.0f) + EPS);
              const f32x4 g0 = *(const f32x4*)(mla_q_norm + l * 512 + lane * 8), g1 = *(const f32x4*)(mla_q_norm + l * 512 + lane * 8 + 4);
              u32x4 w; w.x = pk2(v[0] * rs * g0.x, v[1] * rs * g0.y); w.y = pk2(v[2] * rs * g0.z, v[3] * rs * g0.w); w.z = pk2(v[4] * rs * g1.x, v[5] * rs * g1.y); w.w = pk2(v[6] * rs * g1.z, v[7] * rs * g1.w);
              *(u32x4*)(CQN + (size_t)row * 512 + lane * 8) = w; }
            { const u32x2 raw = *(const u32x2*)(pr + C_BCKV + lane * 4); float v[4];
              v[0] = __uint_as_float(raw.x << 16); v[1] = __uint_as_float(raw.x & 0xffff0000u); v[2] = __uint_as_float(raw.y << 16); v[3] = __uint_as_float(raw.y & 0xffff0000u);
              float ss = v[0] * v[0] + v[1] * v[1] + v[2] * v[2] + v[3] * v[3];
              const float rs = rsqrtf(wave_sum(ss) * (1.0f / 256.0f) + EPS);
              const f32x4 g0 = *(const f32x4*)(mla_kv_norm + l * 256 + lane * 4);
              u32x2 w; w.x = pk2(v[0] * rs * g0.x, v[1] * rs * g0.y); w.y = pk2(v[2] * rs * g0.z, v[3] * rs * g0.w);
              *(u32x2*)(CKVN + (size_t)row * 256 + lane * 4) = w; }
            if (lane < 32) { const float x1 = bf2f(pr[C_BKPE + lane]), x2 = bf2f(pr[C_BKPE + 32 + lane]); const float c = COS[row * 32 + lane], s = SIN[row * 32 + lane];
              KPE[(size_t)row * 64 + lane] = (bf16_t)f2bf(x1 * c - x2 * s); KPE[(size_t)row * 64 + 32 + lane] = (bf16_t)f2bf(x2 * c + x1 * s); }
            { const int hd = lane >> 4, t = lane & 15;
              head_norm_axial(pr + C_CQ + hd * 128, QC + (size_t)row * 512 + hd * 128, gqa_q_norm + l * 128, COS, SIN, row, t, QS_CD);
              const int hk = hd & 1;
              if (lane < 32) head_norm_axial(pr + C_CK + hk * 128, KC + (size_t)row * 256 + hk * 128, gqa_k_norm + l * 128, COS, SIN, row, t, 1.0f); }
        }
        PH_END
        PH_BEGIN
        if PHON(3) { pg8::Gemm g{CQN, (const bf16_t*)(wl + W_UQ), S, 768, 512}; pg8::StaticOrder So; So.init(S, 768, G, bid);
          pg8::EpiBf16 E{QB, 768};
          pg8::gemm_phase<pg8::EpiBf16, pg8::StaticOrder, true, true>(ldsl, g, So, E, wave0); }
        if PHON(4) { pg8::Gemm g{CKVN, (const bf16_t*)(wl + W_UKV), S, 1024, 256}; pg8::StaticOrder So; So.init(S, 1024, G, bid);
          pg8::EpiBf16 E{KVB, 1024};
          pg8::gemm_phase<pg8::EpiBf16, pg8::StaticOrder, true, true>(ldsl, g, So, E, wave0); }
        PH_END
        PH_BEGIN
        for (int rep_ = 0; rep_ < MK_DUP_ATT; ++rep_) {
            const float lam = PAR[l], lam_init = PAR[4 + l];
            const float L2E = 1.4426950408889634f;
            if PHON(6) for (int u = bid; u < 256; u += G) { const int xq = u & 7, hd = xq & 3, qb = (u >> 3) + 32 * (xq >> 2), q0 = qb * 256;
                { const float cb_lo = rel_bias[15 * 8 + hd] * L2E, cb_hi = rel_bias[31 * 8 + hd] * L2E;
                  att::attn_unit_A2(PROJ + (size_t)q0 * LDP + C_AQ + hd * 128, LDP, PROJ + C_AK + hd * 128, LDP, PROJ + C_AV + hd * 128, LDP, S, q0,
                                    TBLA + hd * TBLN, cb_lo, cb_hi, MIX + (size_t)q0 * DM + hd * 128, DM, lam, diff_subln + l * 128, 1.0f - lam_init, (char*)lds, wave0); }
            }
            if PHON(7) for (int u = bid; u < 256; u += G) { const int xq = u & 7, hd = xq & 3, qb = (u >> 3) + 32 * (xq >> 2), q0 = qb * 256;
                { const float sc = 0.07216878364870322f;
                  att::attn_unit<12, 0, 0, 1, 8, 1>(QB + (size_t)q0 * 768 + hd * 192, 768, KVB + hd * 256, 1024, KPE, 64, KVB + hd * 256 + 128, 1024,
                                            0, S, q0, nullptr, 0.f, 0.f, MIX + (size_t)q0 * DM + 512 + hd * 128, DM, nullptr, 0.f, nullptr, 0.f, (char*)lds, wave0, COS, SIN); }
            }
            if PHON(8) for (int u = bid; u < 256; u += G) { const int xq = u & 7, hd = xq & 3, qb = (u >> 3) + 32 * (xq >> 2), q0 = qb * 256;
                { const float sc = 0.08838834764831845f;
                  att::attn_unit<8, 0, 0, 1>(QC + (size_t)q0 * 512 + hd * 128, 512, KC + (hd >> 1) * 128, 256, nullptr, 0, PROJ + C_CV + (hd >> 1) * 128, LDP,
                                           0, S, q0, nullptr, 0.f, 0.f, MIX + (size_t)q0 * DM + 1024 + hd * 128, DM, nullptr, 0.f, nullptr, 0.f, (char*)lds, wave0); }
            }
            if PHON(9) for (int u = bid; u < 256; u += G) { const int xq = u & 7, hd = xq & 3, qb = (u >> 3) + 32 * (xq >> 2), q0 = qb * 256;
                { const float sc = 0.08838834764831845f;
                  const int kb = q0 - 1024 < 0 ? 0 : q0 - 1024, ke = q0 + 256 + 1024 > S ? S : q0 + 256 + 1024;
                  att::attn_unit<8, 1, 0, 1>(PROJ + (size_t)q0 * LDP + C_DQ + hd * 128, LDP, PROJ + C_DK + hd * 128, LDP, nullptr, 0, PROJ + C_DV + hd * 128, LDP,
                                           kb, ke - kb, q0, TBLD + hd * TBLN, 0.f, 0.f, MIX + (size_t)q0 * DM + 1536 + hd * 128, DM, nullptr, 0.f, nullptr, 0.f, (char*)lds, wave0); }
            }
            __syncthreads();
        }
        PH_END
        PH_BEGIN
        if PHON(10) for (int rep_ = 0; rep_ < MK_DUP_GEMM; ++rep_) { pg8::Gemm g{MIX, (const bf16_t*)(wl + W_OUT), S, DM, DM}; pg8::StaticOrder So; So.init(S, DM, G, bid);
          pg8::EpiBf16 E{Y, DM};
          pg8::gemm_phase<pg8::EpiBf16, pg8::StaticOrder, true, true>(ldsl, g, So, E, wave0); }
        PH_END
        PH_BEGIN
        if PHON(11) { int row = gw;
            for (; row + NGW < S; row += 2 * NGW) norm_add_rows<2>(Y, (l == 0 ? x_in : xres), xres, norm_mix_post + l * DM, norm_ffn_pre + l * DM, H, row, NGW, lane);
            for (; row < S; row += NGW) norm_add_rows<1>(Y, (l == 0 ? x_in : xres), xres, norm_mix_post + l * DM, norm_ffn_pre + l * DM, H, row, NGW, lane); }
        PH_END
        PH_BEGIN
        if PHON(12) for (int rep_ = 0; rep_ < MK_DUP_GEMM; ++rep_) { pg8::Gemm g{H, (const bf16_t*)(wl + W_GU), S, NGU, DM}; pg8::StaticOrder So; So.init(S, NGU, G, bid);
          pg8::EpiSwiGLU E{HID, FF};
          pg8::gemm_phase<pg8::EpiSwiGLU, pg8::StaticOrder, true, true>(ldsl, g, So, E, wave0); }
        PH_END
        PH_BEGIN
        if PHON(13) for (int rep_ = 0; rep_ < MK_DUP_GEMM; ++rep_) { pg8::Gemm g{HID, (const bf16_t*)(wl + W_D), S, DM, FF}; pg8::StaticOrder So; So.init(S, DM, G, bid);
          pg8::EpiBf16 E{Y, DM};
          pg8::gemm_phase<pg8::EpiBf16, pg8::StaticOrder, true, true>(ldsl, g, So, E, wave0); }
        PH_END
        PH_BEGIN
        if PHON(14) { int row = gw; const float* gnext = (l + 1 < DEPTH) ? norm_mix_pre + (l + 1) * DM : nullptr;
            for (; row + NGW < S; row += 2 * NGW) norm_add_rows<2>(Y, xres, xres, norm_ffn_post + l * DM, gnext, H, row, NGW, lane);
            for (; row < S; row += NGW) norm_add_rows<1>(Y, xres, xres, norm_ffn_post + l * DM, gnext, H, row, NGW, lane); }
        PH_END
    }
#undef PH_BEGIN
#undef PH_END
}
#undef x_in
#undef rel_bias
#undef norm_mix_pre
#undef norm_mix_post
#undef norm_ffn_pre
#undef norm_ffn_post
#undef w_in
#undef diff_lambda
#undef diff_subln
#undef mla_q_norm
#undef mla_kv_norm
#undef mla_w_uq
#undef mla_w_ukv
#undef gqa_q_norm
#undef gqa_k_norm
#undef w_out
#undef w_gate_up
#undef w_down
#undef xres
#undef ws
#undef PAR
#undef TBLA
#undef TBLD
#undef COS
#undef SIN
#undef H
#undef PROJ
#undef CQN
#undef CKVN
#undef KPE
#undef QC
#undef KC
#undef QB
#undef KVB
#undef MIX
#undef Y
#undef HID
#undef TMP
#undef wl

constexpr int N_PHASES = 1 + DEPTH * 9;

extern "C" void kernel_launch(void* const* d_in, const int* in_sizes, int n_in, void* d_out, int out_size, void* d_ws, size_t ws_size, hipStream_t stream) {
    static int grid = 0;
    if (grid == 0) {
        if (n_in != 18 || in_sizes[0] != S * DM || out_size != S * DM || ws_size < WS_END) {
            fprintf(stderr, "kernel_launch: unexpected shapes (n_in %d, in0 %d, out %d, ws %zu < %zu)\n", n_in, n_in > 0 ? in_sizes[0] : -1, out_size, ws_size, (size_t)WS_END); grid = -1; return; }
        int dev = 0, cus = 0, per_cu = 0;
        if (hipGetDevice(&dev) != hipSuccess || hipDeviceGetAttribute(&cus, hipDeviceAttributeMultiprocessorCount, dev) != hipSuccess) { grid = -1; return; }
        if (hipFuncSetAttribute((const void*)mega_fwd, hipFuncAttributeMaxDynamicSharedMemorySize, LDS_BYTES) != hipSuccess) { fprintf(stderr, "kernel_launch: hipFuncSetAttribute failed\n"); grid = -1; return; }
        if (hipOccupancyMaxActiveBlocksPerMultiprocessor(&per_cu, (const void*)mega_fwd, 512, LDS_BYTES) != hipSuccess || per_cu < 1) { fprintf(stderr, "kernel_launch: occupancy query says %d\n", per_cu); per_cu = 1; }
        (void)hipGetLastError();
        grid = cus;
    }
    if (grid < 0) return;
    if (hipMemsetAsync((char*)d_ws + WS_BAR, 0, WS_BAR_BYTES, stream) != hipSuccess) { fprintf(stderr, "kernel_launch: hipMemsetAsync of the barrier words failed\n"); return; }
    Args a{};
    for (int i = 0; i < 18; ++i) a.in[i] = (const float*)d_in[i];
    a.out = (float*)d_out; a.wsp = (unsigned char*)d_ws;
#if MK_MULTI
    for (int p = 0; p < N_PHASES; ++p) { a.ph_lo = p; a.ph_hi = p + 1; hipLaunchKernelGGL(mega_fwd, dim3(grid), dim3(512), LDS_BYTES, stream, a); }
#else
    a.ph_lo = 0; a.ph_hi = N_PHASES;
    void* kargs[] = {&a};
    hipError_t e = hipLaunchCooperativeKernel((const void*)mega_fwd, dim3(grid), dim3(512), kargs, LDS_BYTES, stream);
    if (e != hipSuccess) fprintf(stderr, "kernel_launch: cooperative launch failed: %s (grid %d)\n", hipGetErrorString(e), grid);
#endif
}
```

Before: 15.61 ms.

## Interleave softmax slices with QK^T and PV MFMAs in NDQ=8 attention loop

For the NDQ=8 attention path (GQA and dilated heads), the QK^T and PV stages are rewritten as hand-scheduled sequences of explicit ds_read_b128 and transposed reads with fine-grained waitcnts. Slices of the previous tile's softmax finish (sum, pack) and the next tile's partial softmax (max, exp) are placed between individual MFMAs so VALU work overlaps matrix-core work. A second ordering (ORD=1) is selected by wave index in the GQA phase so different waves stagger VALU and MFMA phases. The differential-attention lambda scalars are also made wave-uniform via readfirstlane. This adds register pressure and more complex scheduling barriers.

After: 15.53 ms. About the same (-0.5%).

```diff
diff --git a/kernel.hip b/kernel.hip
--- a/kernel.hip
+++ b/kernel.hip
@@ -276,9 +276,12 @@
 #pragma unroll
   for (int r = 0; r < 16; ++r) p0[r] = __builtin_amdgcn_exp2f(p0[r]);
 }
+template <bool EXP1 = true>
 __device__ __forceinline__ void finishSM(f32x16& p0, f32x16& p1, float alpha, float& l_reg, bf16x8& pa0, bf16x8& pa1, bf16x8& pa2, bf16x8& pa3) {
+  if constexpr (EXP1) {
 #pragma unroll
   for (int r = 0; r < 16; ++r) p1[r] = __builtin_amdgcn_exp2f(p1[r]);
+  }
   float sm_[4] = {p0[0], p0[1], p0[2], p0[3]};
 #pragma unroll
   for (int r = 4; r < 16; ++r) sm_[r & 3] += p0[r];
@@ -307,6 +310,85 @@
     else q = qr[d0];
     if (d0 == 0) { p0 = __builtin_amdgcn_mfma_f32_32x32x16_bf16(b0, q, negm, 0, 0, 0); p1 = __builtin_amdgcn_mfma_f32_32x32x16_bf16(b1, q, negm, 0, 0, 0); }
     else { p0 = __builtin_amdgcn_mfma_f32_32x32x16_bf16(b0, q, p0, 0, 0, 0); p1 = __builtin_amdgcn_mfma_f32_32x32x16_bf16(b1, q, p1, 0, 0, 0); } }
+}
+template <int OFF> __device__ __forceinline__ bf16x8 lds_rd128(int a) { bf16x8 r; asm volatile("ds_read_b128 %0, %1 offset:%2" : "=&v"(r) : "v"(a), "i"(OFF) : "memory"); return r; }
+#define SBAR_M() __builtin_amdgcn_sched_barrier(0)
+__device__ __forceinline__ void qkt8_roll(f32x16& p0, f32x16& p1, const f32x16& negm, int kb, const bf16x8* qr) {
+  const int a0 = kb ^ (0 << 5); const bf16x8 x0 = lds_rd128<0>(a0), y0 = lds_rd128<8192>(a0);
+  const int a1 = kb ^ (1 << 5); const bf16x8 x1 = lds_rd128<0>(a1), y1 = lds_rd128<8192>(a1);
+  const int a2 = kb ^ (2 << 5); const bf16x8 x2 = lds_rd128<0>(a2), y2 = lds_rd128<8192>(a2);
+  asm volatile("s_waitcnt lgkmcnt(4)" ::: "memory"); SBAR_M();
+  p0 = __builtin_amdgcn_mfma_f32_32x32x16_bf16(x0, qr[0], negm, 0, 0, 0); p1 = __builtin_amdgcn_mfma_f32_32x32x16_bf16(y0, qr[0], negm, 0, 0, 0);
+  const int a3 = kb ^ (3 << 5); const bf16x8 x3 = lds_rd128<0>(a3), y3 = lds_rd128<8192>(a3);
+  asm volatile("s_waitcnt lgkmcnt(4)" ::: "memory"); SBAR_M();
+  p0 = __builtin_amdgcn_mfma_f32_32x32x16_bf16(x1, qr[1], p0, 0, 0, 0); p1 = __builtin_amdgcn_mfma_f32_32x32x16_bf16(y1, qr[1], p1, 0, 0, 0);
+  const int a4 = kb ^ (4 << 5); const bf16x8 x4 = lds_rd128<0>(a4), y4 = lds_rd128<8192>(a4);
+  asm volatile("s_waitcnt lgkmcnt(4)" ::: "memory"); SBAR_M();
+  p0 = __builtin_amdgcn_mfma_f32_32x32x16_bf16(x2, qr[2], p0, 0, 0, 0); p1 = __builtin_amdgcn_mfma_f32_32x32x16_bf16(y2, qr[2], p1, 0, 0, 0);
+  const int a5 = kb ^ (5 << 5); const bf16x8 x5 = lds_rd128<0>(a5), y5 = lds_rd128<8192>(a5);
+  asm volatile("s_waitcnt lgkmcnt(4)" ::: "memory"); SBAR_M();
+  p0 = __builtin_amdgcn_mfma_f32_32x32x16_bf16(x3, qr[3], p0, 0, 0, 0); p1 = __builtin_amdgcn_mfma_f32_32x32x16_bf16(y3, qr[3], p1, 0, 0, 0);
+  const int a6 = kb ^ (6 << 5); const bf16x8 x6 = lds_rd128<0>(a6), y6 = lds_rd128<8192>(a6);
+  asm volatile("s_waitcnt lgkmcnt(4)" ::: "memory"); SBAR_M();
+  p0 = __builtin_amdgcn_mfma_f32_32x32x16_bf16(x4, qr[4], p0, 0, 0, 0); p1 = __builtin_amdgcn_mfma_f32_32x32x16_bf16(y4, qr[4], p1, 0, 0, 0);
+  const int a7 = kb ^ (7 << 5); const bf16x8 x7 = lds_rd128<0>(a7), y7 = lds_rd128<8192>(a7);
+  asm volatile("s_waitcnt lgkmcnt(4)" ::: "memory"); SBAR_M();
+  p0 = __builtin_amdgcn_mfma_f32_32x32x16_bf16(x5, qr[5], p0, 0, 0, 0); p1 = __builtin_amdgcn_mfma_f32_32x32x16_bf16(y5, qr[5], p1, 0, 0, 0);
+  asm volatile("s_waitcnt lgkmcnt(2)" ::: "memory"); SBAR_M();
+  p0 = __builtin_amdgcn_mfma_f32_32x32x16_bf16(x6, qr[6], p0, 0, 0, 0); p1 = __builtin_amdgcn_mfma_f32_32x32x16_bf16(y6, qr[6], p1, 0, 0, 0);
+  asm volatile("s_waitcnt lgkmcnt(0)" ::: "memory"); SBAR_M();
+  p0 = __builtin_amdgcn_mfma_f32_32x32x16_bf16(x7, qr[7], p0, 0, 0, 0); p1 = __builtin_amdgcn_mfma_f32_32x32x16_bf16(y7, qr[7], p1, 0, 0, 0);
+}
+
+#define PK4S(P, BASE, OUT) do { unsigned a0 = cvtpk(P[BASE + 0], P[BASE + 1]), a1 = cvtpk(P[BASE + 2], P[BASE + 3]);   \
+    unsigned b0 = cvtpk(P[BASE + 4], P[BASE + 5]), b1 = cvtpk(P[BASE + 6], P[BASE + 7]);                              \
+    auto r0 = __builtin_amdgcn_permlane32_swap(a0, b0, false, false); auto r1 = __builtin_amdgcn_permlane32_swap(a1, b1, false, false); \
+    u32x4 w = {r0[0], r1[0], r0[1], r1[1]}; OUT = *reinterpret_cast<bf16x8*>(&w); } while (0)
+template <int K>
+__device__ __forceinline__ void fsm_slice(f32x16& p0, f32x16& p1, float alpha, float& l_reg, bf16x8& pa0, bf16x8& pa1, bf16x8& pa2, bf16x8& pa3, float (&sm)[4]) {
+  if constexpr (K == 2) {
+    sm[0] = p0[0]; sm[1] = p0[1]; sm[2] = p0[2]; sm[3] = p0[3];
+#pragma unroll
+    for (int r = 4; r < 16; ++r) sm[r & 3] += p0[r];
+  } else if constexpr (K == 3) {
+#pragma unroll
+    for (int r = 0; r < 16; ++r) sm[r & 3] += p1[r];
+  } else if constexpr (K == 4) {
+    float ps = (sm[0] + sm[1]) + (sm[2] + sm[3]);
+    { auto rr = __builtin_amdgcn_permlane32_swap(__float_as_uint(ps), __float_as_uint(ps), false, false);
+      ps = __uint_as_float(rr[0]) + __uint_as_float(rr[1]); }
+    l_reg = l_reg * alpha + ps;
+    PK4S(p0, 0, pa0);
+  } else if constexpr (K == 5) { PK4S(p0, 8, pa1);
+  } else if constexpr (K == 6) { PK4S(p1, 0, pa2);
+  } else if constexpr (K == 7) { PK4S(p1, 8, pa3); }
+}
+template <int K>
+__device__ __forceinline__ void psm_slice(f32x16& p0, f32x16& p1, float& mC, float& alpha, float (&mx)[4]) {
+  if constexpr (K == 0) { mx[0] = p0[0]; mx[1] = p0[1]; mx[2] = p0[2]; mx[3] = p0[3]; }
+  else if constexpr (K >= 1 && K <= 3) {
+#pragma unroll
+    for (int r = 4 * K; r < 4 * K + 4; ++r) mx[r & 3] = fmaxf(mx[r & 3], p0[r]);
+  } else if constexpr (K >= 4 && K <= 7) {
+#pragma unroll
+    for (int r = 4 * (K - 4); r < 4 * (K - 4) + 4; ++r) mx[r & 3] = fmaxf(mx[r & 3], p1[r]);
+  } else if constexpr (K == 8) {
+    float pmax = fmaxf(fmaxf(mx[0], mx[1]), fmaxf(mx[2], mx[3]));
+    { auto rr = __builtin_amdgcn_permlane32_swap(__float_as_uint(pmax), __float_as_uint(pmax), false, false);
+      pmax = fmaxf(__uint_as_float(rr[0]), __uint_as_float(rr[1])); }
+    if (__builtin_expect(__all(pmax <= THR2), 1)) { alpha = 1.f; }
+    else { const float delta = fmaxf(pmax, 0.f); alpha = __builtin_amdgcn_exp2f(-delta); mC += delta;
+#pragma unroll
+      for (int r = 0; r < 16; ++r) p0[r] -= delta;
+#pragma unroll
+      for (int r = 0; r < 16; ++r) p1[r] -= delta; }
+  } else if constexpr (K >= 9 && K <= 12) {
+#pragma unroll
+    for (int r = 4 * (K - 9); r < 4 * (K - 9) + 4; ++r) p0[r] = __builtin_amdgcn_exp2f(p0[r]);
+  } else if constexpr (K >= 13 && K <= 15) {
+#pragma unroll
+    for (int r = (K == 13 ? 0 : K == 14 ? 6 : 11); r < (K == 13 ? 6 : K == 14 ? 11 : 16); ++r) p1[r] = __builtin_amdgcn_exp2f(p1[r]);
+  }
 }
 __device__ __forceinline__ int v_st(int k, int c) { const int kk = (k & ~0xC) | ((k & 4) << 1) | ((k & 8) >> 1); return ((kk >> 3) * 4 + (c >> 5)) * 512 + ((kk & 7) * 32 + (c & 31)) * 2; }
 __device__ __forceinline__ int v_rd_base(int lane) { return ((lane & 3) << 3) | (((lane >> 2) & 3) << 6) | (((lane >> 4) & 1) << 5) | (((lane >> 5) & 1) << 8); }
@@ -378,10 +460,114 @@
 #undef PK
 }
 
+__device__ __forceinline__ void qkt8_fsm(f32x16& p0, f32x16& p1, const f32x16& negm, int kb, const bf16x8* qr, f32x16& q0p, f32x16& q1p, float alpha, float& l_reg, bf16x8& pa0, bf16x8& pa1, bf16x8& pa2, bf16x8& pa3) {
+  float sm[4];
+  const int a0 = kb ^ (0 << 5); const bf16x8 x0 = lds_rd128<0>(a0), y0 = lds_rd128<8192>(a0);
+  const int a1 = kb ^ (1 << 5); const bf16x8 x1 = lds_rd128<0>(a1), y1 = lds_rd128<8192>(a1);
+  const int a2 = kb ^ (2 << 5); const bf16x8 x2 = lds_rd128<0>(a2), y2 = lds_rd128<8192>(a2);
+  asm volatile("s_waitcnt lgkmcnt(4)" ::: "memory"); SBAR();
+  p0 = __builtin_amdgcn_mfma_f32_32x32x16_bf16(x0, qr[0], negm, 0, 0, 0); p1 = __builtin_amdgcn_mfma_f32_32x32x16_bf16(y0, qr[0], negm, 0, 0, 0);
+  fsm_slice<0>(q0p, q1p, alpha, l_reg, pa0, pa1, pa2, pa3, sm); SBAR();
+  const int a3 = kb ^ (3 << 5); const bf16x8 x3 = lds_rd128<0>(a3), y3 = lds_rd128<8192>(a3);
+  asm volatile("s_waitcnt lgkmcnt(4)" ::: "memory"); SBAR();
+  p0 = __builtin_amdgcn_mfma_f32_32x32x16_bf16(x1, qr[1], p0, 0, 0, 0); p1 = __builtin_amdgcn_mfma_f32_32x32x16_bf16(y1, qr[1], p1, 0, 0, 0);
+  fsm_slice<1>(q0p, q1p, alpha, l_reg, pa0, pa1, pa2, pa3, sm); SBAR();
+  const int a4 = kb ^ (4 << 5); const bf16x8 x4 = lds_rd128<0>(a4), y4 = lds_rd128<8192>(a4);
+  asm volatile("s_waitcnt lgkmcnt(4)" ::: "memory"); SBAR();
+  p0 = __builtin_amdgcn_mfma_f32_32x32x16_bf16(x2, qr[2], p0, 0, 0, 0); p1 = __builtin_amdgcn_mfma_f32_32x32x16_bf16(y2, qr[2], p1, 0, 0, 0);
+  fsm_slice<2>(q0p, q1p, alpha, l_reg, pa0, pa1, pa2, pa3, sm); SBAR();
+  const int a5 = kb ^ (5 << 5); const bf16x8 x5 = lds_rd128<0>(a5), y5 = lds_rd128<8192>(a5);
+  asm volatile("s_waitcnt lgkmcnt(4)" ::: "memory"); SBAR();
+  p0 = __builtin_amdgcn_mfma_f32_32x32x16_bf16(x3, qr[3], p0, 0, 0, 0); p1 = __builtin_amdgcn_mfma_f32_32x32x16_bf16(y3, qr[3], p1, 0, 0, 0);
+  fsm_slice<3>(q0p, q1p, alpha, l_reg, pa0, pa1, pa2, pa3, sm); SBAR();
+  const int a6 = kb ^ (6 << 5); const bf16x8 x6 = lds_rd128<0>(a6), y6 = lds_rd128<8192>(a6);
+  asm volatile("s_waitcnt lgkmcnt(4)" ::: "memory"); SBAR();
+  p0 = __builtin_amdgcn_mfma_f32_32x32x16_bf16(x4, qr[4], p0, 0, 0, 0); p1 = __builtin_amdgcn_mfma_f32_32x32x16_bf16(y4, qr[4], p1, 0, 0, 0);
+  fsm_slice<4>(q0p, q1p, alpha, l_reg, pa0, pa1, pa2, pa3, sm); SBAR();
+  const int a7 = kb ^ (7 << 5); const bf16x8 x7 = lds_rd128<0>(a7), y7 = lds_rd128<8192>(a7);
+  asm volatile("s_waitcnt lgkmcnt(4)" ::: "memory"); SBAR();
+  p0 = __builtin_amdgcn_mfma_f32_32x32x16_bf16(x5, qr[5], p0, 0, 0, 0); p1 = __builtin_amdgcn_mfma_f32_32x32x16_bf16(y5, qr[5], p1, 0, 0, 0);
+  fsm_slice<5>(q0p, q1p, alpha, l_reg, pa0, pa1, pa2, pa3, sm); SBAR();
+  asm volatile("s_waitcnt lgkmcnt(2)" ::: "memory"); SBAR();
+  p0 = __builtin_amdgcn_mfma_f32_32x32x16_bf16(x6, qr[6], p0, 0, 0, 0); p1 = __builtin_amdgcn_mfma_f32_32x32x16_bf16(y6, qr[6], p1, 0, 0, 0);
+  fsm_slice<6>(q0p, q1p, alpha, l_reg, pa0, pa1, pa2, pa3, sm); SBAR();
+  asm volatile("s_waitcnt lgkmcnt(0)" ::: "memory"); SBAR();
+  p0 = __builtin_amdgcn_mfma_f32_32x32x16_bf16(x7, qr[7], p0, 0, 0, 0); p1 = __builtin_amdgcn_mfma_f32_32x32x16_bf16(y7, qr[7], p1, 0, 0, 0);
+  fsm_slice<7>(q0p, q1p, alpha, l_reg, pa0, pa1, pa2, pa3, sm); SBAR();
+}
+__device__ __forceinline__ void pv_psm(f32x16* o, int vb, bf16x8 pa0, bf16x8 pa1, bf16x8 pa2, bf16x8 pa3, f32x16& n0, f32x16& n1, float& mC, float& alpha) {
+  float mx[4];
+#define PK(L, H) (bf16x8){L[0], L[1], L[2], L[3], H[0], H[1], H[2], H[3]}
+  const s16x4 l0 = tr_read<v_rd_off(0, 0, 0)>(vb), h0 = tr_read<v_rd_off(0, 0, 1)>(vb);
+  const s16x4 l1 = tr_read<v_rd_off(0, 1, 0)>(vb), h1 = tr_read<v_rd_off(0, 1, 1)>(vb);
+  const s16x4 l2 = tr_read<v_rd_off(0, 2, 0)>(vb), h2 = tr_read<v_rd_off(0, 2, 1)>(vb);
+  const s16x4 l3 = tr_read<v_rd_off(0, 3, 0)>(vb), h3 = tr_read<v_rd_off(0, 3, 1)>(vb);
+  asm volatile("s_waitcnt lgkmcnt(6)" ::: "memory"); SBAR();
+  o[0] = __builtin_amdgcn_mfma_f32_32x32x16_bf16(pa0, PK(l0, h0), o[0], 0, 0, 0);
+  psm_slice<0>(n0, n1, mC, alpha, mx); SBAR();
+  const s16x4 l4 = tr_read<v_rd_off(1, 0, 0)>(vb), h4 = tr_read<v_rd_off(1, 0, 1)>(vb);
+  asm volatile("s_waitcnt lgkmcnt(6)" ::: "memory"); SBAR();
+  o[0] = __builtin_amdgcn_mfma_f32_32x32x16_bf16(pa1, PK(l1, h1), o[0], 0, 0, 0);
+  psm_slice<1>(n0, n1, mC, alpha, mx); SBAR();
+  const s16x4 l5 = tr_read<v_rd_off(1, 1, 0)>(vb), h5 = tr_read<v_rd_off(1, 1, 1)>(vb);
+  asm volatile("s_waitcnt lgkmcnt(6)" ::: "memory"); SBAR();
+  o[0] = __builtin_amdgcn_mfma_f32_32x32x16_bf16(pa2, PK(l2, h2), o[0], 0, 0, 0);
+  psm_slice<2>(n0, n1, mC, alpha, mx); SBAR();
+  const s16x4 l6 = tr_read<v_rd_off(1, 2, 0)>(vb), h6 = tr_read<v_rd_off(1, 2, 1)>(vb);
+  asm volatile("s_waitcnt lgkmcnt(6)" ::: "memory"); SBAR();
+  o[0] = __builtin_amdgcn_mfma_f32_32x32x16_bf16(pa3, PK(l3, h3), o[0], 0, 0, 0);
+  psm_slice<3>(n0, n1, mC, alpha, mx); SBAR();
+  const s16x4 l7 = tr_read<v_rd_off(1, 3, 0)>(vb), h7 = tr_read<v_rd_off(1, 3, 1)>(vb);
+  asm volatile("s_waitcnt lgkmcnt(6)" ::: "memory"); SBAR();
+  o[1] = __builtin_amdgcn_mfma_f32_32x32x16_bf16(pa0, PK(l4, h4), o[1], 0, 0, 0);
+  psm_slice<4>(n0, n1, mC, alpha, mx); SBAR();
+  const s16x4 l8 = tr_read<v_rd_off(2, 0, 0)>(vb), h8 = tr_read<v_rd_off(2, 0, 1)>(vb);
+  asm volatile("s_waitcnt lgkmcnt(6)" ::: "memory"); SBAR();
+  o[1] = __builtin_amdgcn_mfma_f32_32x32x16_bf16(pa1, PK(l5, h5), o[1], 0, 0, 0);
+  psm_slice<5>(n0, n1, mC, alpha, mx); SBAR();
+  const s16x4 l9 = tr_read<v_rd_off(2, 1, 0)>(vb), h9 = tr_read<v_rd_off(2, 1, 1)>(vb);
+  asm volatile("s_waitcnt lgkmcnt(6)" ::: "memory"); SBAR();
+  o[1] = __builtin_amdgcn_mfma_f32_32x32x16_bf16(pa2, PK(l6, h6), o[1], 0, 0, 0);
+  psm_slice<6>(n0, n1, mC, alpha, mx); SBAR();
+  const s16x4 l10 = tr_read<v_rd_off(2, 2, 0)>(vb), h10 = tr_read<v_rd_off(2, 2, 1)>(vb);
+  asm volatile("s_waitcnt lgkmcnt(6)" ::: "memory"); SBAR();
+  o[1] = __builtin_amdgcn_mfma_f32_32x32x16_bf16(pa3, PK(l7, h7), o[1], 0, 0, 0);
+  psm_slice<7>(n0, n1, mC, alpha, mx); SBAR();
+  const s16x4 l11 = tr_read<v_rd_off(2, 3, 0)>(vb), h11 = tr_read<v_rd_off(2, 3, 1)>(vb);
+  asm volatile("s_waitcnt lgkmcnt(6)" ::: "memory"); SBAR();
+  o[2] = __builtin_amdgcn_mfma_f32_32x32x16_bf16(pa0, PK(l8, h8), o[2], 0, 0, 0);
+  psm_slice<8>(n0, n1, mC, alpha, mx); SBAR();
+  const s16x4 l12 = tr_read<v_rd_off(3, 0, 0)>(vb), h12 = tr_read<v_rd_off(3, 0, 1)>(vb);
+  asm volatile("s_waitcnt lgkmcnt(6)" ::: "memory"); SBAR();
+  o[2] = __builtin_amdgcn_mfma_f32_32x32x16_bf16(pa1, PK(l9, h9), o[2], 0, 0, 0);
+  psm_slice<9>(n0, n1, mC, alpha, mx); SBAR();
+  const s16x4 l13 = tr_read<v_rd_off(3, 1, 0)>(vb), h13 = tr_read<v_rd_off(3, 1, 1)>(vb);
+  asm volatile("s_waitcnt lgkmcnt(6)" ::: "memory"); SBAR();
+  o[2] = __builtin_amdgcn_mfma_f32_32x32x16_bf16(pa2, PK(l10, h10), o[2], 0, 0, 0);
+  psm_slice<10>(n0, n1, mC, alpha, mx); SBAR();
+  const s16x4 l14 = tr_read<v_rd_off(3, 2, 0)>(vb), h14 = tr_read<v_rd_off(3, 2, 1)>(vb);
+  asm volatile("s_waitcnt lgkmcnt(6)" ::: "memory"); SBAR();
+  o[2] = __builtin_amdgcn_mfma_f32_32x32x16_bf16(pa3, PK(l11, h11), o[2], 0, 0, 0);
+  psm_slice<11>(n0, n1, mC, alpha, mx); SBAR();
+  const s16x4 l15 = tr_read<v_rd_off(3, 3, 0)>(vb), h15 = tr_read<v_rd_off(3, 3, 1)>(vb);
+  asm volatile("s_waitcnt lgkmcnt(6)" ::: "memory"); SBAR();
+  o[3] = __builtin_amdgcn_mfma_f32_32x32x16_bf16(pa0, PK(l12, h12), o[3], 0, 0, 0);
+  psm_slice<12>(n0, n1, mC, alpha, mx); SBAR();
+  asm volatile("s_waitcnt lgkmcnt(4)" ::: "memory"); SBAR();
+  o[3] = __builtin_amdgcn_mfma_f32_32x32x16_bf16(pa1, PK(l13, h13), o[3], 0, 0, 0);
+  psm_slice<13>(n0, n1, mC, alpha, mx); SBAR();
+  asm volatile("s_waitcnt lgkmcnt(2)" ::: "memory"); SBAR();
+  o[3] = __builtin_amdgcn_mfma_f32_32x32x16_bf16(pa2, PK(l14, h14), o[3], 0, 0, 0);
+  psm_slice<14>(n0, n1, mC, alpha, mx); SBAR();
+  asm volatile("s_waitcnt lgkmcnt(0)" ::: "memory"); SBAR();
+  o[3] = __builtin_amdgcn_mfma_f32_32x32x16_bf16(pa3, PK(l15, h15), o[3], 0, 0, 0);
+  psm_slice<15>(n0, n1, mC, alpha, mx); SBAR();
+#undef PK
+}
 constexpr int LDS_K_OFF = 2 * SHM_V, LDS_WS_OFF = LDS_K_OFF + 2 * 12 * 2048, LDS_TBL_OFF = LDS_WS_OFF + NW * 64 * 4, LDS_Q_OFF = LDS_TBL_OFF + ((TBLN * 4 + 15) / 16) * 16;
 static_assert(LDS_Q_OFF + NW * 8192 <= 163840, "attention LDS map");
 
-template <int NDQ, int BIAS, int EPI, int SDEPTH, int NQL = 0, int ROPEQ = 0>
+template <int NDQ, int BIAS, int EPI, int SDEPTH, int NQL = 0, int ROPEQ = 0, int ORD = 0>
 __device__ __forceinline__ void attn_unit(const bf16_t* __restrict__ Qb, int ldq, const bf16_t* __restrict__ Kh, int ldk, const bf16_t* __restrict__ K2, int ldk2,
                                           const bf16_t* __restrict__ Vh, int ldv, int kbeg, int nkeys, int q0, const float* __restrict__ tblg, float cb_lo, float cb_hi,
                                           bf16_t* __restrict__ Obf, int ldo, float* __restrict__ tmp, float lam, const float* __restrict__ subln, float post, char* lds, const int wave0, const float* __restrict__ cosp = nullptr, const float* __restrict__ sinp = nullptr) {
@@ -443,27 +629,70 @@
 #define NEGM_UPD(kt0) do { float nmj_ = -mC; if constexpr (BIAS) { const int dlo_ = (kt0) - q0 - 255, dhi_ = (kt0) + 63 - q0; if (dlo_ >= 1024) nmj_ += cb_hi; else if (dhi_ <= -1024) nmj_ += cb_lo; } \
     if (__any(nmj_ != nm_cur)) { nm_cur = nmj_; _Pragma("unroll") for (int r = 0; r < 16; ++r) negm[r] = nmj_; } } while (0)
   f32x16 pA0, pA1, pB0, pB1; float alA, alB; bf16x8 pa0, pa1, pa2, pa3; const int NT = nkeys / KVBLK;
+  const int kb0 = (int)(uintptr_t)K_lds + r32 * ROWB + (((r32 & 15) << 4) ^ (hi << 4));
+#define QKT(P0, P1, KOFF) do { if constexpr (NDQ == 8 && NQL == 0) qkt8_roll(P0, P1, negm, kb0 + (KOFF), qr); else qkt<NDQ, NQL>(P0, P1, negm, K_lds + (KOFF), qr, qls, r32, hi); } while (0)
   constexpr int SE = 0, SO = SDEPTH - 1;
   SLOAD(SE, kbeg); asm volatile("s_waitcnt vmcnt(0)" ::: "memory"); SWRITE(0, SE); __syncthreads();
-  NEGM_UPD(kbeg); qkt<NDQ, NQL>(pA0, pA1, negm, K_lds, qr, qls, r32, hi); BIASADD(pA0, pA1, kbeg); partialSM<true>(pA0, pA1, mC, alA);
+  constexpr bool SLICED = (NDQ == 8 && NQL == 0);
+  NEGM_UPD(kbeg); QKT(pA0, pA1, 0); BIASADD(pA0, pA1, kbeg); partialSM<true>(pA0, pA1, mC, alA);
+  if constexpr (SLICED) {
+#pragma unroll
+    for (int r = 0; r < 16; ++r) pA1[r] = __builtin_amdgcn_exp2f(pA1[r]); }
   SLOAD(SO, kbeg + KVBLK); if constexpr (SDEPTH == 2) { if (2 < NT) SLOAD(SE, kbeg + 2 * KVBLK); }
   SWAIT(); SWRITE(1, SO); __syncthreads();
+  if constexpr (NDQ == 8 && NQL == 0) {
   for (int j = 1; j + 1 < NT; j += 2) {
-    NEGM_UPD(kbeg + j * KVBLK); SBAR(); qkt<NDQ, NQL>(pB0, pB1, negm, K_lds + SHM_K, qr, qls, r32, hi);
+    if constexpr (ORD == 0) {
+    NEGM_UPD(kbeg + j * KVBLK); SBAR();
+    qkt8_fsm(pB0, pB1, negm, kb0 + SHM_K, qr, pA0, pA1, alA, l_reg, pa0, pa1, pa2, pa3);
+    SLOAD(SO, kbeg + (j + SDEPTH) * KVBLK); SBAR();
+    BIASADD(pB0, pB1, kbeg + j * KVBLK); SBAR();
+    pv_psm(o, vb0, pa0, pa1, pa2, pa3, pB0, pB1, mC, alB);
+    } else {
+    finishSM<false>(pA0, pA1, alA, l_reg, pa0, pa1, pa2, pa3); SBAR();
+    NEGM_UPD(kbeg + j * KVBLK); SBAR(); qkt8_roll(pB0, pB1, negm, kb0 + SHM_K, qr); SBAR();
+    SLOAD(SO, kbeg + (j + SDEPTH) * KVBLK); SBAR();
+    BIASADD(pB0, pB1, kbeg + j * KVBLK); partialSM<false>(pB0, pB1, mC, alB);
+    _Pragma("unroll") for (int r = 0; r < 16; ++r) pB1[r] = __builtin_amdgcn_exp2f(pB1[r]);
+    SBAR(); pv_d0(o, vb0, pa0, pa1, pa2, pa3);
+    }
+    __syncthreads(); SWAIT(); SWRITE(0, SE);
+    RESC(alB); __syncthreads();
+    if constexpr (ORD == 0) {
+    NEGM_UPD(kbeg + (j + 1) * KVBLK); SBAR();
+    qkt8_fsm(pA0, pA1, negm, kb0, qr, pB0, pB1, alB, l_reg, pa0, pa1, pa2, pa3);
+    if (SDEPTH == 1 || j + 3 < NT) SLOAD(SE, kbeg + (j + 1 + SDEPTH) * KVBLK); SBAR();
+    BIASADD(pA0, pA1, kbeg + (j + 1) * KVBLK); SBAR();
+    pv_psm(o, vb0 + (int)SHM_V, pa0, pa1, pa2, pa3, pA0, pA1, mC, alA);
+    } else {
+    finishSM<false>(pB0, pB1, alB, l_reg, pa0, pa1, pa2, pa3); SBAR();
+    NEGM_UPD(kbeg + (j + 1) * KVBLK); SBAR(); qkt8_roll(pA0, pA1, negm, kb0, qr); SBAR();
+    if (SDEPTH == 1 || j + 3 < NT) SLOAD(SE, kbeg + (j + 1 + SDEPTH) * KVBLK); SBAR();
+    BIASADD(pA0, pA1, kbeg + (j + 1) * KVBLK); partialSM<false>(pA0, pA1, mC, alA);
+    _Pragma("unroll") for (int r = 0; r < 16; ++r) pA1[r] = __builtin_amdgcn_exp2f(pA1[r]);
+    SBAR(); pv_d0(o, vb0 + (int)SHM_V, pa0, pa1, pa2, pa3);
+    }
+    __syncthreads(); SWAIT(); SWRITE(1, SO);
+    RESC(alA); __syncthreads();
+  }
+  } else {
+  for (int j = 1; j + 1 < NT; j += 2) {
+    NEGM_UPD(kbeg + j * KVBLK); SBAR(); QKT(pB0, pB1, SHM_K);
     finishSM(pA0, pA1, alA, l_reg, pa0, pa1, pa2, pa3); SBAR();
     SLOAD(SO, kbeg + (j + SDEPTH) * KVBLK); SBAR();
     pv_d0(o, vb0, pa0, pa1, pa2, pa3); BIASADD(pB0, pB1, kbeg + j * KVBLK); partialSM<false>(pB0, pB1, mC, alB);
     __syncthreads(); SWAIT(); SWRITE(0, SE);
     RESC(alB); __syncthreads();
-    NEGM_UPD(kbeg + (j + 1) * KVBLK); SBAR(); qkt<NDQ, NQL>(pA0, pA1, negm, K_lds, qr, qls, r32, hi);
+    NEGM_UPD(kbeg + (j + 1) * KVBLK); SBAR(); QKT(pA0, pA1, 0);
     finishSM(pB0, pB1, alB, l_reg, pa0, pa1, pa2, pa3); SBAR();
     if (SDEPTH == 1 || j + 3 < NT) SLOAD(SE, kbeg + (j + 1 + SDEPTH) * KVBLK); SBAR();
     pv_d0(o, vb0 + (int)SHM_V, pa0, pa1, pa2, pa3); BIASADD(pA0, pA1, kbeg + (j + 1) * KVBLK); partialSM<false>(pA0, pA1, mC, alA);
     __syncthreads(); SWAIT(); SWRITE(1, SO);
     RESC(alA); __syncthreads();
   }
-  NEGM_UPD(kbeg + (NT - 1) * KVBLK); SBAR(); qkt<NDQ, NQL>(pB0, pB1, negm, K_lds + SHM_K, qr, qls, r32, hi);
-  finishSM(pA0, pA1, alA, l_reg, pa0, pa1, pa2, pa3); SBAR();
+  }
+  NEGM_UPD(kbeg + (NT - 1) * KVBLK); SBAR(); QKT(pB0, pB1, SHM_K);
+  finishSM<!SLICED>(pA0, pA1, alA, l_reg, pa0, pa1, pa2, pa3); SBAR();
   pv_d0(o, vb0, pa0, pa1, pa2, pa3); BIASADD(pB0, pB1, kbeg + (NT - 1) * KVBLK); partialSM<false>(pB0, pB1, mC, alB);
   __syncthreads(); RESC(alB);
   finishSM(pB0, pB1, alB, l_reg, pa0, pa1, pa2, pa3); SBAR();
@@ -505,6 +734,7 @@
 #undef RESC
 #undef BIASADD
 #undef NEGM_UPD
+#undef QKT
 }
 
 template <int M>
@@ -941,7 +1171,7 @@
         PH_END
         PH_BEGIN
         for (int rep_ = 0; rep_ < MK_DUP_ATT; ++rep_) {
-            const float lam = PAR[l], lam_init = PAR[4 + l];
+            const float lam = __int_as_float(__builtin_amdgcn_readfirstlane(__float_as_int(PAR[l]))), lam_init = __int_as_float(__builtin_amdgcn_readfirstlane(__float_as_int(PAR[4 + l])));
             const float L2E = 1.4426950408889634f;
             if PHON(6) for (int u = bid; u < 256; u += G) { const int xq = u & 7, hd = xq & 3, qb = (u >> 3) + 32 * (xq >> 2), q0 = qb * 256;
                 { const float cb_lo = rel_bias[15 * 8 + hd] * L2E, cb_hi = rel_bias[31 * 8 + hd] * L2E;
@@ -955,7 +1185,8 @@
             }
             if PHON(8) for (int u = bid; u < 256; u += G) { const int xq = u & 7, hd = xq & 3, qb = (u >> 3) + 32 * (xq >> 2), q0 = qb * 256;
                 { const float sc = 0.08838834764831845f;
-                  att::attn_unit<8, 0, 0, 1>(QC + (size_t)q0 * 512 + hd * 128, 512, KC + (hd >> 1) * 128, 256, nullptr, 0, PROJ + C_CV + (hd >> 1) * 128, LDP,
+                  if (wave0 < 4) att::attn_unit<8, 0, 0, 1, 0, 0, 0>(QC + (size_t)q0 * 512 + hd * 128, 512, KC + (hd >> 1) * 128, 256, nullptr, 0, PROJ + C_CV + (hd >> 1) * 128, LDP,
+                                           0, S, q0, nullptr, 0.f, 0.f, MIX + (size_t)q0 * DM + 1024 + hd * 128, DM, nullptr, 0.f, nullptr, 0.f, (char*)lds, wave0); else att::attn_unit<8, 0, 0, 1, 0, 0, 1>(QC + (size_t)q0 * 512 + hd * 128, 512, KC + (hd >> 1) * 128, 256, nullptr, 0, PROJ + C_CV + (hd >> 1) * 128, LDP,
                                            0, S, q0, nullptr, 0.f, 0.f, MIX + (size_t)q0 * DM + 1024 + hd * 128, DM, nullptr, 0.f, nullptr, 0.f, (char*)lds, wave0); }
             }
             if PHON(9) for (int u = bid; u < 256; u += G) { const int xq = u & 7, hd = xq & 3, qb = (u >> 3) + 32 * (xq >> 2), q0 = qb * 256;
```
